# Performance work log

Hardware: AMD Instinct MI355X
Metric: run time of the kernel (lower is better)

Reference implementation:

```python
"""Two layers of a hybrid streaming encoder trunk (Hymba-style parallel head groups:
forgetting-attention heads + RG-LRU channel groups, then a squared-ReLU MLP), run for
two request groups that share every parameter array.

Inputs
  x_prompt   (BATCH, SEQ, D_MODEL)          first SEQ frames of BATCH new streams (positions 0..SEQ-1)
  x_sample   (DEC_BATCH, DEC_SEQ, D_MODEL)  next DEC_SEQ frames of DEC_BATCH running streams
  cache_k    (DEPTH, DEC_BATCH, PAST_LEN, N_HEADS, HEAD_DIM)  QK-normed keys of the past frames
  cache_v    (DEPTH, DEC_BATCH, PAST_LEN, N_HEADS, HEAD_DIM)  values of the past frames
  cache_logf (DEPTH, DEC_BATCH, PAST_LEN, N_HEADS)            per-row, per-head log forget value
  state_h    (DEPTH, DEC_BATCH, LRU_WIDTH)                    RG-LRU hidden state
  state_conv (DEPTH, DEC_BATCH, CONV_W - 1, LRU_WIDTH)        last conv input rows
  + weights (leading DEPTH axis).

Output tuple
  (y_prompt   (BATCH, SEQ, D_MODEL),
   y_sample   (DEC_BATCH, DEC_SEQ, D_MODEL),
   k_prompt   (DEPTH, BATCH, SEQ, N_HEADS, HEAD_DIM),
   v_prompt   (DEPTH, BATCH, SEQ, N_HEADS, HEAD_DIM),
   logf_prompt(DEPTH, BATCH, SEQ, N_HEADS),
   h_prompt   (DEPTH, BATCH, LRU_WIDTH),
   conv_prompt(DEPTH, BATCH, CONV_W - 1, LRU_WIDTH),
   k_sample   (DEPTH, DEC_BATCH, DEC_SEQ, N_HEADS, HEAD_DIM),
   v_sample   (DEPTH, DEC_BATCH, DEC_SEQ, N_HEADS, HEAD_DIM),
   logf_sample(DEPTH, DEC_BATCH, DEC_SEQ, N_HEADS),
   h_sample   (DEPTH, DEC_BATCH, LRU_WIDTH),
   conv_sample(DEPTH, DEC_BATCH, CONV_W - 1, LRU_WIDTH))
"""
import math
import jax, jax.numpy as jnp
from jax import lax

D_MODEL = 1024
BATCH = 32
SEQ = 2048
DEPTH = 2
DEC_BATCH = 32
DEC_SEQ = 16
PAST_LEN = 1024

N_HEADS = 8
HEAD_DIM = 64
ATTN_WIDTH = N_HEADS * HEAD_DIM
LRU_WIDTH = D_MODEL - ATTN_WIDTH
LRU_BLOCKS = 8
LRU_BLOCK_DIM = LRU_WIDTH // LRU_BLOCKS
CONV_W = 4
RGLRU_C = 8.0
D_FF = 4 * D_MODEL
Q_BLOCK = 128
EPS = 1e-6
ATTN_SCALE = 1.0 / math.sqrt(HEAD_DIM)
SPLITS = (ATTN_WIDTH, 2 * ATTN_WIDTH, 3 * ATTN_WIDTH, 3 * ATTN_WIDTH + N_HEADS,
          3 * ATTN_WIDTH + N_HEADS + LRU_WIDTH)
IN_WIDTH = 3 * ATTN_WIDTH + N_HEADS + 2 * LRU_WIDTH


def rms_norm(x, g):
    xf = x.astype(jnp.float32)
    y = xf * lax.rsqrt(jnp.mean(xf * xf, axis=-1, keepdims=True) + EPS)
    return (y * g).astype(x.dtype)


def fox_attend(q, k, v, cq, ck, q_pos, k_pos):
    """q (B,Tq,H,Dh), k/v (B,Tk,H,Dh), cq (B,Tq,H), ck (B,Tk,H) cumulative log-forget.
    logit[t,s] = q_t.k_s/sqrt(d) + c_t - c_s  (= sum_{s<j<=t} log f_j), for s <= t."""
    s = jnp.einsum('bqhd,bkhd->bhqk', q, k, preferred_element_type=jnp.float32) * ATTN_SCALE
    s = s + jnp.transpose(cq, (0, 2, 1))[:, :, :, None] - jnp.transpose(ck, (0, 2, 1))[:, :, None, :]
    mask = k_pos[None, :] <= q_pos[:, None]
    s = jnp.where(mask[None, None], s, -jnp.inf)
    p = jax.nn.softmax(s, axis=-1).astype(v.dtype)
    return jnp.einsum('bhqk,bkhd->bqhd', p, v)


def fox_prompt(q, k, v, logf):
    B, T, H, Dh = q.shape
    c = jnp.cumsum(logf, axis=1)
    nb = T // Q_BLOCK
    qb = jnp.transpose(q.reshape(B, nb, Q_BLOCK, H, Dh), (1, 0, 2, 3, 4))
    cqb = jnp.transpose(c.reshape(B, nb, Q_BLOCK, H), (1, 0, 2, 3))
    posb = jnp.arange(T, dtype=jnp.int32).reshape(nb, Q_BLOCK)
    kpos = jnp.arange(T, dtype=jnp.int32)

    def one_block(args):
        qi, cqi, pi = args
        return fox_attend(qi, k, v, cqi, c, pi, kpos)

    out = lax.map(one_block, (qb, cqb, posb))
    return jnp.transpose(out, (1, 0, 2, 3, 4)).reshape(B, T, H, Dh)


def fox_sample(q, k, v, logf, k_past, v_past, logf_past):
    P = k_past.shape[1]
    T = q.shape[1]
    k_all = jnp.concatenate([k_past.astype(k.dtype), k], axis=1)
    v_all = jnp.concatenate([v_past.astype(v.dtype), v], axis=1)
    c_all = jnp.cumsum(jnp.concatenate([logf_past.astype(jnp.float32), logf], axis=1), axis=1)
    q_pos = P + jnp.arange(T, dtype=jnp.int32)
    k_pos = jnp.arange(P + T, dtype=jnp.int32)
    return fox_attend(q, k_all, v_all, c_all[:, P:], c_all, q_pos, k_pos)


def causal_conv(x, buf, w, b):
    """x (B,T,W), buf (B,CONV_W-1,W) previous input rows, w (CONV_W,W), b (W,)."""
    T = x.shape[1]
    xp = jnp.concatenate([buf.astype(x.dtype), x], axis=1)
    y = sum(xp[:, j:j + T] * w[j] for j in range(CONV_W)) + b
    return y.astype(x.dtype), xp[:, -(CONV_W - 1):]


def rg_lru(x, h0, w_ga, b_ga, w_gx, b_gx, lam):
    """Real-gated linear recurrent unit. x (B,T,W), h0 (B,W)."""
    B, T, W = x.shape
    xb = x.reshape(B, T, LRU_BLOCKS, LRU_BLOCK_DIM)
    r = jax.nn.sigmoid((jnp.einsum('btnc,ncd->btnd', xb, w_ga).reshape(B, T, W) + b_ga).astype(jnp.float32))
    i = jax.nn.sigmoid((jnp.einsum('btnc,ncd->btnd', xb, w_gx).reshape(B, T, W) + b_gx).astype(jnp.float32))
    log_a = -RGLRU_C * r * jax.nn.softplus(-lam.astype(jnp.float32))
    a = jnp.exp(log_a)
    bterm = jnp.sqrt(-jnp.expm1(2.0 * log_a)) * (i * x.astype(jnp.float32))
    bterm = bterm.at[:, 0].add(a[:, 0] * h0.astype(jnp.float32))

    def combine(left, right):
        a1, b1 = left
        a2, b2 = right
        return a1 * a2, a2 * b1 + b2

    _, h = lax.associative_scan(combine, (a, bterm), axis=1)
    return h, h[:, -1]


def hybrid_layer(x, past, ln1, w_in, b_f, q_gain, k_gain, conv_w, conv_b, w_ga, b_ga,
                 w_gx, b_gx, lam, g_ao, g_lo, w_out, ln2, w_up, w_down):
    B, T, _ = x.shape
    h = rms_norm(x, ln1)
    proj = h @ w_in
    q, k, v, f, xr, yg = jnp.split(proj, SPLITS, axis=-1)
    q = rms_norm(q.reshape(B, T, N_HEADS, HEAD_DIM), q_gain)
    k = rms_norm(k.reshape(B, T, N_HEADS, HEAD_DIM), k_gain)
    v = v.reshape(B, T, N_HEADS, HEAD_DIM)
    logf = jax.nn.log_sigmoid((f + b_f).astype(jnp.float32))

    if past is None:
        attn = fox_prompt(q, k, v, logf)
        h0 = jnp.zeros((B, LRU_WIDTH), jnp.float32)
        conv_buf = jnp.zeros((B, CONV_W - 1, LRU_WIDTH), x.dtype)
    else:
        k_past, v_past, logf_past, h0, conv_buf = past
        attn = fox_sample(q, k, v, logf, k_past, v_past, logf_past)

    xc, new_conv = causal_conv(xr, conv_buf, conv_w, conv_b)
    hs, h_last = rg_lru(xc, h0, w_ga, b_ga, w_gx, b_gx, lam)
    lru_out = jax.nn.gelu(yg) * hs.astype(x.dtype)

    mixed = jnp.concatenate([rms_norm(attn.reshape(B, T, ATTN_WIDTH), g_ao),
                             rms_norm(lru_out, g_lo)], axis=-1)
    x = x + mixed @ w_out
    h2 = rms_norm(x, ln2)
    x = x + jnp.square(jax.nn.relu(h2 @ w_up)) @ w_down
    return x, (k, v, logf, h_last, new_conv)


def setup_inputs(seed: int = 0) -> dict:
    key = jax.random.key(seed)
    ks = jax.random.split(key, 32)
    f32 = jnp.float32
    nrm = lambda k, shape, s: jax.random.normal(k, shape, f32) * s
    u = jax.random.uniform(ks[14], (DEPTH, LRU_WIDTH), f32, 0.9, 0.999)
    return {
        "x_prompt": nrm(ks[0], (BATCH, SEQ, D_MODEL), 1.0),
        "x_sample": nrm(ks[1], (DEC_BATCH, DEC_SEQ, D_MODEL), 1.0),
        "cache_k": nrm(ks[2], (DEPTH, DEC_BATCH, PAST_LEN, N_HEADS, HEAD_DIM), 1.0),
        "cache_v": nrm(ks[3], (DEPTH, DEC_BATCH, PAST_LEN, N_HEADS, HEAD_DIM), 1.0),
        "cache_logf": jax.nn.log_sigmoid(3.0 + nrm(ks[4], (DEPTH, DEC_BATCH, PAST_LEN, N_HEADS), 1.0)),
        "state_h": nrm(ks[5], (DEPTH, DEC_BATCH, LRU_WIDTH), 0.5),
        "state_conv": nrm(ks[6], (DEPTH, DEC_BATCH, CONV_W - 1, LRU_WIDTH), 1.0),
        "ln1": 1.0 + nrm(ks[7], (DEPTH, D_MODEL), 0.02),
        "w_in": nrm(ks[8], (DEPTH, D_MODEL, IN_WIDTH), D_MODEL ** -0.5),
        "b_f": 3.0 + nrm(ks[9], (DEPTH, N_HEADS), 0.5),
        "q_gain": 1.0 + nrm(ks[10], (DEPTH, HEAD_DIM), 0.02),
        "k_gain": 1.0 + nrm(ks[11], (DEPTH, HEAD_DIM), 0.02),
        "conv_w": nrm(ks[12], (DEPTH, CONV_W, LRU_WIDTH), CONV_W ** -0.5),
        "conv_b": nrm(ks[13], (DEPTH, LRU_WIDTH), 0.02),
        "w_gate_a": nrm(ks[15], (DEPTH, LRU_BLOCKS, LRU_BLOCK_DIM, LRU_BLOCK_DIM), LRU_BLOCK_DIM ** -0.5),
        "b_gate_a": nrm(ks[16], (DEPTH, LRU_WIDTH), 0.1),
        "w_gate_x": nrm(ks[17], (DEPTH, LRU_BLOCKS, LRU_BLOCK_DIM, LRU_BLOCK_DIM), LRU_BLOCK_DIM ** -0.5),
        "b_gate_x": nrm(ks[18], (DEPTH, LRU_WIDTH), 0.1),
        "lru_lambda": jnp.log(u) - jnp.log1p(-u),
        "g_attn_out": 1.0 + nrm(ks[19], (DEPTH, ATTN_WIDTH), 0.02),
        "g_lru_out": 1.0 + nrm(ks[20], (DEPTH, LRU_WIDTH), 0.02),
        "w_out": nrm(ks[21], (DEPTH, D_MODEL, D_MODEL), D_MODEL ** -0.5),
        "ln2": 1.0 + nrm(ks[22], (DEPTH, D_MODEL), 0.02),
        "w_up": nrm(ks[23], (DEPTH, D_MODEL, D_FF), D_MODEL ** -0.5),
        "w_down": nrm(ks[24], (DEPTH, D_FF, D_MODEL), D_FF ** -0.5),
    }


def reference(x_prompt, x_sample, cache_k, cache_v, cache_logf, state_h, state_conv,
              ln1, w_in, b_f, q_gain, k_gain, conv_w, conv_b, w_gate_a, b_gate_a,
              w_gate_x, b_gate_x, lru_lambda, g_attn_out, g_lru_out, w_out, ln2, w_up, w_down):
    yp, ys = x_prompt, x_sample
    kp, vp, fp, hp, cp = [], [], [], [], []
    kss, vss, fss, hss, css = [], [], [], [], []
    for l in range(DEPTH):
        params = (ln1[l], w_in[l], b_f[l], q_gain[l], k_gain[l], conv_w[l], conv_b[l],
                  w_gate_a[l], b_gate_a[l], w_gate_x[l], b_gate_x[l], lru_lambda[l],
                  g_attn_out[l], g_lru_out[l], w_out[l], ln2[l], w_up[l], w_down[l])
        yp, (k1, v1, f1, h1, c1) = hybrid_layer(yp, None, *params)
        ys, (k2, v2, f2, h2, c2) = hybrid_layer(
            ys, (cache_k[l], cache_v[l], cache_logf[l], state_h[l], state_conv[l]), *params)
        kp.append(k1); vp.append(v1); fp.append(f1); hp.append(h1); cp.append(c1)
        kss.append(k2); vss.append(v2); fss.append(f2); hss.append(h2); css.append(c2)
    return (yp, ys,
            jnp.stack(kp), jnp.stack(vp), jnp.stack(fp), jnp.stack(hp), jnp.stack(cp),
            jnp.stack(kss), jnp.stack(vss), jnp.stack(fss), jnp.stack(hss), jnp.stack(css))
```

## Files before the change

kernel.hip:

```cpp
#include <hip/hip_runtime.h>
#include <hip/hip_cooperative_groups.h>
#include <hip/hip_bf16.h>
#include <cstdio>
#include <cstdint>
#include <cmath>
namespace cg = cooperative_groups;

constexpr int DM_ = 1024, NB_ = 32, T_ = 2048, DB_ = 32, DT_ = 16, PAST_ = 1024, NH_ = 8, HD_ = 64, AW_ = 512, LW_ = 512, FF_ = 4096, DEPTH_ = 2;
constexpr int MP_ = NB_ * T_;
constexpr int MS_ = DB_ * DT_;
constexpr int M_ = MP_ + MS_;
constexpr int NIN_ = 2816;
constexpr int INW_ = 2568;
constexpr float EPS_ = 1e-6f;
constexpr float LOG2E_ = 1.4426950408889634f;
constexpr float C2_ = 0.125f * 1.4426950408889634f;

namespace pg8 {
#define PG8_LAS __attribute__((address_space(3)))
typedef unsigned short bf16_t;
typedef short bf16x8 __attribute__((ext_vector_type(8)));
typedef float f32x4 __attribute__((ext_vector_type(4)));
typedef unsigned u32x4 __attribute__((ext_vector_type(4)));
constexpr int BM = 256, BK = 64, HALF = 128, HTB = HALF * BK * 2  , STAGE_BYTES = 8 * HTB, NXCD = 8, WGM = 8;

__host__ __device__ __forceinline__ int lds_byte(int r, int c) { const int st = (r >> 4) * 2 + (c >> 5), rr = r & 15, cc = c & 31, ob = rr * 64 + cc * 2; return st * 1024 + (ob ^ (((ob >> 9) & 1) << 5)); }
__host__ __device__ __forceinline__ void stage_rc(int b, int& R, int& C) { const int st = b / 1024, sb = b % 1024, swz = sb ^ (((sb >> 9) & 1) << 5); R = (st >> 1) * 16 + swz / 64; C = (st & 1) * 32 + (swz % 64) / 2; }
__host__ __device__ __forceinline__ int perm32(int rho) { const int n = rho >> 4, i = rho & 15; return 8 * (i >> 2) + 4 * n + (i & 3); }

struct Unit { int pm, pn; };
struct Gemm { const bf16_t* A; const bf16_t* Bt; int M, N, K; };

struct StaticOrder {
    int nM, nN, nwg, G, c;
    __host__ __device__ void init(int M, int N, int G_, int c_) { nM = M / BM; nN = N / BM; nwg = nM * nN; G = G_; c = c_; }
    __host__ __device__ bool next(int i, Unit& u) const {
        const long L = (long)i * G + c; if (L >= nwg) return false;
        int wgid = (int)L; { const int q = nwg / NXCD, r = nwg % NXCD, xcd = wgid % NXCD, off = wgid / NXCD; wgid = (xcd < r ? xcd * (q + 1) : r * (q + 1) + (xcd - r) * q) + off; }
        const int nig = WGM * nN, gid = wgid / nig, fm = gid * WGM, gsz = (nM - fm) < WGM ? (nM - fm) : WGM;
        u.pm = fm + ((wgid % nig) % gsz); u.pn = (wgid % nig) / gsz; return true;
    }
    __device__ __forceinline__ void a_ready(const Unit&) const {}
    __device__ __forceinline__ void done(const Unit&) const {}
};

__device__ __forceinline__ unsigned cvt_pk_bf16(float lo, float hi) { unsigned r; asm volatile("v_cvt_pk_bf16_f32 %0, %1, %2" : "=v"(r) : "v"(lo), "v"(hi)); return r; }

typedef float f32x2 __attribute__((ext_vector_type(2)));
__device__ __forceinline__ float gelu_tanh(float x) {
    const float u = 0.7978845608028654f * (x + 0.044715f * x * x * x);
    const float e = __builtin_amdgcn_exp2f(-2.0f * 1.4426950408889634f * u);
    return x * __builtin_amdgcn_rcpf(1.0f + e);
}
__device__ __forceinline__ float log_sigmoid_f(float z) { return fminf(z, 0.f) - log1pf(__expf(-fabsf(z))); }

struct EpiIn {
    static constexpr bool PERM = true, AFTER_DRAIN = false;
    bf16_t* act; float* out; size_t slot; int l; const float *ss, *qg, *kg, *bfp;
    __device__ __forceinline__ void operator()(const f32x4 (&acc)[2][2][4][2], const Unit& u, int wr, int wc, int fr, int fq) const {
        const int kind = u.pn >> 1;
        const bool samp = u.pm >= (65536 / 256);
        const int colb = (u.pn & 1) * 256 + 64 * wc + 8 * fq;
        f32x4 g[2][2];
#pragma unroll
        for (int bj = 0; bj < 2; ++bj)
#pragma unroll
            for (int n = 0; n < 2; ++n) {
                g[bj][n] = (f32x4){1.f, 1.f, 1.f, 1.f};
                if (kind == 0) g[bj][n] = *(const f32x4*)(qg + 32 * bj + 8 * fq + 4 * n) * (0.125f * 1.4426950408889634f);
                if (kind == 1) g[bj][n] = *(const f32x4*)(kg + 32 * bj + 8 * fq + 4 * n);
            }
        float rsv[2][4];
#pragma unroll
        for (int ai = 0; ai < 2; ++ai)
#pragma unroll
            for (int m = 0; m < 4; ++m) rsv[ai][m] = ss[u.pm * BM + ai * HALF + wr * 64 + m * 16 + fr];
#pragma unroll
        for (int ai = 0; ai < 2; ++ai)
#pragma unroll
            for (int m = 0; m < 4; ++m) {
                const int row = u.pm * BM + ai * HALF + wr * 64 + m * 16 + fr;
                const float rs = __builtin_amdgcn_rsqf(rsv[ai][m] * (1.0f / 1024.0f) + 1e-6f);
                f32x4 v[2][2];
#pragma unroll
                for (int bj = 0; bj < 2; ++bj)
#pragma unroll
                    for (int n = 0; n < 2; ++n) v[bj][n] = acc[ai][bj][m][n] * rs;
                if (kind <= 1) {
                    float s = 0.f;
#pragma unroll
                    for (int bj = 0; bj < 2; ++bj)
#pragma unroll
                        for (int n = 0; n < 2; ++n) { const f32x4 x = v[bj][n]; s += (x[0] * x[0] + x[1] * x[1]) + (x[2] * x[2] + x[3] * x[3]); }
                    s += __shfl_xor(s, 16); s += __shfl_xor(s, 32);
                    const float inv = __builtin_amdgcn_rsqf(s * (1.0f / 64.0f) + 1e-6f);
#pragma unroll
                    for (int bj = 0; bj < 2; ++bj)
#pragma unroll
                        for (int n = 0; n < 2; ++n) v[bj][n] = v[bj][n] * inv * g[bj][n];
                }
                if (kind == 5) {
                    if (wc == 0 && fq == 0) {
                        float* lf = out + (samp ? (size_t)204079104 + (size_t)l * 4096 + (size_t)(row - 65536) * 8 : (size_t)201850880 + (size_t)l * 524288 + (size_t)row * 8);
#pragma unroll
                        for (int n = 0; n < 2; ++n) { const f32x4 b = *(const f32x4*)(bfp + 4 * n); f32x4 o;
#pragma unroll
                            for (int j = 0; j < 4; ++j) o[j] = log_sigmoid_f(v[0][n][j] + b[j]);
                            *(f32x4*)(lf + 4 * n) = o; }
                    }
                } else {
                    if (kind == 4) {
#pragma unroll
                        for (int bj = 0; bj < 2; ++bj)
#pragma unroll
                            for (int n = 0; n < 2; ++n)
#pragma unroll
                                for (int j = 0; j < 4; ++j) v[bj][n][j] = gelu_tanh(v[bj][n][j]);
                    }
                    bf16_t* rowp = act + (size_t)kind * slot + (size_t)row * 512 + colb;
#pragma unroll
                    for (int bj = 0; bj < 2; ++bj) { u32x4 w; w.x = cvt_pk_bf16(v[bj][0][0], v[bj][0][1]); w.y = cvt_pk_bf16(v[bj][0][2], v[bj][0][3]); w.z = cvt_pk_bf16(v[bj][1][0], v[bj][1][1]); w.w = cvt_pk_bf16(v[bj][1][2], v[bj][1][3]);
                        *(u32x4*)(rowp + 32 * bj) = w; }
                    if (kind == 1 || kind == 2) {
                        const size_t ob = samp ? (size_t)203030528 + (size_t)(kind - 1) * 524288 + (size_t)l * 262144 + (size_t)(row - 65536) * 512
                                               : (size_t)67633152 + (size_t)(kind - 1) * 67108864 + (size_t)l * 33554432 + (size_t)row * 512;
                        float* op = out + ob + colb;
#pragma unroll
                        for (int bj = 0; bj < 2; ++bj)
#pragma unroll
                            for (int n = 0; n < 2; ++n) *(f32x4*)(op + 32 * bj + 4 * n) = v[bj][n];
                    }
                }
            }
    }
};

struct EpiRes {
    static constexpr bool PERM = true, AFTER_DRAIN = false;
    const float* xin_p; const float* xin_s; float* yout; bf16_t* xb; float* ssacc; int wb;
    __device__ __forceinline__ void operator()(const f32x4 (&acc)[2][2][4][2], const Unit& u, int wr, int wc, int fr, int fq) const {
        const bool samp = u.pm >= (65536 / 256);
        const int col0 = u.pn * BM + wc * 32 + 8 * fq;
        const float* xbase = samp ? xin_s + (size_t)(u.pm * BM - 65536) * 1024 : xin_p + (size_t)(u.pm * BM) * 1024;
#pragma unroll
        for (int ai = 0; ai < 2; ++ai) {
            f32x4 pre[4][2][2];
#pragma unroll
            for (int m = 0; m < 4; ++m) { const float* xr_ = xbase + (size_t)(ai * HALF + wr * 64 + m * 16 + fr) * 1024 + col0;
#pragma unroll
                for (int bj = 0; bj < 2; ++bj) { pre[m][bj][0] = *(const f32x4*)(xr_ + bj * HALF); pre[m][bj][1] = *(const f32x4*)(xr_ + bj * HALF + 4); } }
#pragma unroll
            for (int m = 0; m < 4; ++m) {
                const int row = u.pm * BM + ai * HALF + wr * 64 + m * 16 + fr;
                float* yr = yout + (size_t)row * 1024;
                float s = 0.f;
#pragma unroll
                for (int bj = 0; bj < 2; ++bj) {
                    const f32x4 x0 = pre[m][bj][0] + acc[ai][bj][m][0];
                    const f32x4 x1 = pre[m][bj][1] + acc[ai][bj][m][1];
                    *(f32x4*)(yr + col0 + bj * HALF) = x0; *(f32x4*)(yr + col0 + bj * HALF + 4) = x1;
                    if (wb) {
                        s += (x0[0] * x0[0] + x0[1] * x0[1]) + (x0[2] * x0[2] + x0[3] * x0[3]) + (x1[0] * x1[0] + x1[1] * x1[1]) + (x1[2] * x1[2] + x1[3] * x1[3]);
                        u32x4 w; w.x = cvt_pk_bf16(x0[0], x0[1]); w.y = cvt_pk_bf16(x0[2], x0[3]); w.z = cvt_pk_bf16(x1[0], x1[1]); w.w = cvt_pk_bf16(x1[2], x1[3]);
                        *(u32x4*)(xb + (size_t)row * 1024 + col0 + bj * HALF) = w;
                    }
                }
                if (wb) { s += __shfl_xor(s, 16); s += __shfl_xor(s, 32); if (fq == 0) atomicAdd(ssacc + row, s); }
            }
            asm volatile("" ::: "memory");
        }
    }
};

struct EpiUp {
    static constexpr bool PERM = true, AFTER_DRAIN = false;
    bf16_t* H; const float* ss;
    __device__ __forceinline__ void operator()(const f32x4 (&acc)[2][2][4][2], const Unit& u, int wr, int wc, int fr, int fq) const {
        const int col0 = u.pn * BM + wc * 32 + 8 * fq;
        float rsv[2][4];
#pragma unroll
        for (int ai = 0; ai < 2; ++ai)
#pragma unroll
            for (int m = 0; m < 4; ++m) rsv[ai][m] = ss[u.pm * BM + ai * HALF + wr * 64 + m * 16 + fr];
#pragma unroll
        for (int ai = 0; ai < 2; ++ai)
#pragma unroll
            for (int m = 0; m < 4; ++m) {
                const int row = u.pm * BM + ai * HALF + wr * 64 + m * 16 + fr;
                const float rs = __builtin_amdgcn_rsqf(rsv[ai][m] * (1.0f / 1024.0f) + 1e-6f);
                bf16_t* hr = H + (size_t)row * 4096 + col0;
#pragma unroll
                for (int bj = 0; bj < 2; ++bj) {
                    f32x4 x0 = acc[ai][bj][m][0] * rs, x1 = acc[ai][bj][m][1] * rs;
#pragma unroll
                    for (int j = 0; j < 4; ++j) { const float a = fmaxf(x0[j], 0.f), b = fmaxf(x1[j], 0.f); x0[j] = a * a; x1[j] = b * b; }
                    u32x4 w; w.x = cvt_pk_bf16(x0[0], x0[1]); w.y = cvt_pk_bf16(x0[2], x0[3]); w.z = cvt_pk_bf16(x1[0], x1[1]); w.w = cvt_pk_bf16(x1[2], x1[3]);
                    *(u32x4*)(hr + bj * HALF) = w;
                }
            }
    }
};

template <class Epi, class Sched, bool ALIGN_EPI = false, bool SP2 = false, bool HEADPERM = false>
__device__ __forceinline__ void gemm_phase(PG8_LAS unsigned char* lds, const Gemm g, const Sched& S, const Epi& E) {
    int tid_l = threadIdx.x; asm volatile("" : "+v"(tid_l)); const int tid = tid_l, wid = __builtin_amdgcn_readfirstlane(tid >> 6), lane = tid & 63, wr = wid >> 2, wc = wid & 3, fr = lane & 15, fq = lane >> 4;
    const int K = g.K, nt = K / BK;
    unsigned voffA[2], voffB[2];
#pragma unroll
    for (int i = 0; i < 2; ++i) { int R, C; stage_rc(tid * 16 + i * 8192, R, C); const int Rb0 = Epi::PERM ? ((R & ~31) + perm32(R & 31)) : R; const int Rb = HEADPERM ? (64 * (Rb0 >> 5) + (Rb0 & 31)) : Rb0;
        voffA[i] = (unsigned)(R * K + C) * 2u; voffB[i] = (unsigned)(Rb * K + C) * 2u; }
    const size_t kstep = (size_t)(BK * 2);
    const size_t hstep = (size_t)HALF * K * 2;
    const size_t tstep = 2 * hstep; const size_t hstepB = HEADPERM ? (size_t)32 * K * 2 : hstep;
    const unsigned ldsw = (unsigned)wid * 1024u;
    const int aoff = lds_byte(wr * 64 + fr, fq * 8), boff = lds_byte(wc * 32 + fr, fq * 8);
#define PG8_SA(b, h) (((b) * 2 + (h)) * HTB)
#define PG8_SB(b, h) ((4 + (b) * 2 + (h)) * HTB)
#define PG8_STAGE(bufoff, gbase, voff) do { _Pragma("unroll") for (int _i = 0; _i < 2; ++_i) \
        __builtin_amdgcn_global_load_lds((const unsigned*)((const char*)(gbase) + (voff)[_i]), (PG8_LAS unsigned*)(lds + (bufoff) + ldsw + _i * 8192), 16, 0, 0); } while (0)
#define PG8_LDA(dst, b, h) do { _Pragma("unroll") for (int m = 0; m < 4; ++m) _Pragma("unroll") for (int k = 0; k < 2; ++k) dst[m][k] = *(const PG8_LAS bf16x8*)(lds + PG8_SA(b, h) + aoff + m * 2048 + k * 1024); } while (0)
#define PG8_LDB(dst, b, h) do { _Pragma("unroll") for (int n = 0; n < 2; ++n) _Pragma("unroll") for (int k = 0; k < 2; ++k) dst[n][k] = *(const PG8_LAS bf16x8*)(lds + PG8_SB(b, h) + boff + n * 2048 + k * 1024); } while (0)
#define PG8_MMA(ai, bj, At, Bt) do { __builtin_amdgcn_s_setprio(1); _Pragma("unroll") for (int m = 0; m < 4; ++m) _Pragma("unroll") for (int n = 0; n < 2; ++n) _Pragma("unroll") for (int k = 0; k < 2; ++k) \
        acc[ai][bj][m][n] = __builtin_amdgcn_mfma_f32_16x16x32_bf16(Bt[n][k], At[m][k], acc[ai][bj][m][n], 0, 0, 0); __builtin_amdgcn_s_setprio(0); } while (0)
#define PG8_WAIT_V(n) asm volatile("s_waitcnt vmcnt(" #n ")" ::: "memory")
#define PG8_WAIT_L(n) asm volatile("s_waitcnt lgkmcnt(" #n ")" ::: "memory")
#define PG8_BAR __builtin_amdgcn_s_barrier()
#define PG8_SCHED __builtin_amdgcn_sched_barrier(0)
    Unit cur, nxt; int ui = 0;
    if (!S.next(0, cur)) return;
    f32x4 acc[2][2][4][2];
#pragma unroll
    for (int a = 0; a < 2; ++a)
#pragma unroll
        for (int b = 0; b < 2; ++b)
#pragma unroll
            for (int m = 0; m < 4; ++m)
#pragma unroll
                for (int n = 0; n < 2; ++n) acc[a][b][m][n] = (f32x4){0.f, 0.f, 0.f, 0.f};
    bf16x8 At[4][2], B0[2][2], B1[2][2];
    const char* cA = (const char*)g.A + (size_t)cur.pm * tstep; const char* cB = (const char*)g.Bt + (size_t)cur.pn * tstep;
    S.a_ready(cur);
    if constexpr (SP2) {
        PG8_STAGE(PG8_SB(0, 0), cB, voffB); PG8_STAGE(PG8_SB(0, 1), cB + hstepB, voffB); PG8_STAGE(PG8_SA(0, 0), cA, voffA); PG8_STAGE(PG8_SA(0, 1), cA + hstep, voffA);
        if (wr == 1) PG8_BAR;
        PG8_WAIT_V(2); PG8_BAR;
        PG8_STAGE(PG8_SB(1, 0), cB + kstep, voffB); PG8_STAGE(PG8_SA(1, 0), cA + kstep, voffA); PG8_STAGE(PG8_SB(1, 1), cB + hstepB + kstep, voffB);
        PG8_WAIT_V(6); PG8_BAR;
    } else {
        PG8_STAGE(PG8_SB(0, 0), cB, voffB); PG8_STAGE(PG8_SA(0, 0), cA, voffA); PG8_STAGE(PG8_SB(0, 1), cB + hstepB, voffB); PG8_STAGE(PG8_SA(0, 1), cA + hstep, voffA);
        if (wr == 1) PG8_BAR;
        PG8_WAIT_V(4); PG8_BAR;
        PG8_STAGE(PG8_SB(1, 0), cB + kstep, voffB); PG8_STAGE(PG8_SA(1, 0), cA + kstep, voffA); PG8_STAGE(PG8_SB(1, 1), cB + hstepB + kstep, voffB);
        PG8_WAIT_V(6); PG8_BAR;
    }
    for (;;) {
        const bool has_next = S.next(ui + 1, nxt);
        const char* nA = has_next ? (const char*)g.A + (size_t)nxt.pm * tstep : cA; const char* nB = has_next ? (const char*)g.Bt + (size_t)nxt.pn * tstep : cB;
        for (int t = 0; t < nt; t += 2) {
            const bool last = (t == nt - 2);
            const char* a1 = cA + (size_t)(t + 1) * kstep;
            const char* a2 = last ? nA : cA + (size_t)(t + 2) * kstep; const char* b2 = last ? nB : cB + (size_t)(t + 2) * kstep;
            const char* a3 = a2 + kstep; const char* b3 = b2 + kstep;
            if (last && has_next) S.a_ready(nxt);
            if constexpr (SP2) {
            PG8_LDB(B0, 0, 0); PG8_LDB(B1, 0, 1); PG8_SCHED; PG8_LDA(At, 0, 0); PG8_STAGE(PG8_SA(1, 1), a1 + hstep, voffA);
            PG8_WAIT_V(8); PG8_WAIT_L(0); PG8_BAR; PG8_MMA(0, 0, At, B0); PG8_MMA(0, 1, At, B1); PG8_BAR; PG8_SCHED;
            PG8_LDA(At, 0, 1); PG8_STAGE(PG8_SB(0, 0), b2, voffB); PG8_STAGE(PG8_SB(0, 1), b2 + hstepB, voffB); PG8_STAGE(PG8_SA(0, 0), a2, voffA);
            PG8_WAIT_V(8); PG8_WAIT_L(0); PG8_BAR; PG8_MMA(1, 0, At, B0); PG8_MMA(1, 1, At, B1); PG8_BAR; PG8_SCHED;
            PG8_LDB(B0, 1, 0); PG8_LDB(B1, 1, 1); PG8_SCHED; PG8_LDA(At, 1, 0); PG8_STAGE(PG8_SA(0, 1), a2 + hstep, voffA);
            PG8_WAIT_V(8); PG8_WAIT_L(0); PG8_BAR; PG8_MMA(0, 0, At, B0); PG8_MMA(0, 1, At, B1); PG8_BAR; PG8_SCHED;
            PG8_LDA(At, 1, 1); PG8_STAGE(PG8_SB(1, 0), b3, voffB); PG8_STAGE(PG8_SB(1, 1), b3 + hstepB, voffB); PG8_STAGE(PG8_SA(1, 0), a3, voffA);
            PG8_WAIT_V(8); PG8_WAIT_L(0); PG8_BAR; PG8_MMA(1, 0, At, B0); PG8_MMA(1, 1, At, B1); PG8_BAR; PG8_SCHED;
            } else {
            PG8_LDB(B0, 0, 0); PG8_SCHED; PG8_LDA(At, 0, 0); PG8_STAGE(PG8_SA(1, 1), a1 + hstep, voffA);
            PG8_WAIT_L(8); PG8_BAR; PG8_WAIT_L(0); PG8_MMA(0, 0, At, B0); PG8_BAR; PG8_SCHED;
            PG8_LDB(B1, 0, 1); PG8_STAGE(PG8_SB(0, 0), b2, voffB);
            PG8_BAR; PG8_WAIT_L(0); PG8_MMA(0, 1, At, B1); PG8_BAR;
            PG8_LDA(At, 0, 1); PG8_STAGE(PG8_SA(0, 0), a2, voffA);
            PG8_BAR; PG8_WAIT_L(0); PG8_MMA(1, 0, At, B0); PG8_BAR; PG8_SCHED;
            PG8_STAGE(PG8_SB(0, 1), b2 + hstepB, voffB);
            PG8_WAIT_V(6); PG8_BAR; PG8_MMA(1, 1, At, B1); PG8_BAR;
            PG8_LDB(B0, 1, 0); PG8_SCHED; PG8_LDA(At, 1, 0); PG8_STAGE(PG8_SA(0, 1), a2 + hstep, voffA);
            PG8_WAIT_L(8); PG8_BAR; PG8_WAIT_L(0); PG8_MMA(0, 0, At, B0); PG8_BAR; PG8_SCHED;
            PG8_LDB(B1, 1, 1); PG8_STAGE(PG8_SB(1, 0), b3, voffB);
            PG8_BAR; PG8_WAIT_L(0); PG8_MMA(0, 1, At, B1); PG8_BAR;
            PG8_LDA(At, 1, 1); PG8_STAGE(PG8_SA(1, 0), a3, voffA);
            PG8_BAR; PG8_WAIT_L(0); PG8_MMA(1, 0, At, B0); PG8_BAR; PG8_SCHED;
            PG8_STAGE(PG8_SB(1, 1), b3 + hstepB, voffB);
            PG8_WAIT_V(6); PG8_BAR; PG8_MMA(1, 1, At, B1); PG8_BAR;
            }
        }
        if constexpr (ALIGN_EPI) { if (wr == 0) PG8_BAR; }
        if constexpr (!Epi::AFTER_DRAIN) { E(acc, cur, wr, wc, fr, fq); S.done(cur); }
        if (!has_next) break;
#pragma unroll
        for (int a = 0; a < 2; ++a)
#pragma unroll
            for (int b = 0; b < 2; ++b)
#pragma unroll
                for (int m = 0; m < 4; ++m)
#pragma unroll
                    for (int n = 0; n < 2; ++n) acc[a][b][m][n] = (f32x4){0.f, 0.f, 0.f, 0.f};
        cur = nxt; cA = nA; cB = nB; ++ui;
        if constexpr (ALIGN_EPI) { if (wr == 1) PG8_BAR; }
    }
    PG8_WAIT_V(0);
    if constexpr (!ALIGN_EPI) { if (wr == 0) PG8_BAR; }
    PG8_BAR;
    if constexpr (Epi::AFTER_DRAIN) { E.fused(acc, cur, wr, wc, fr, fq, lds, wid, lane); S.done(cur); }
#undef PG8_SA
#undef PG8_SB
#undef PG8_STAGE
#undef PG8_LDA
#undef PG8_LDB
#undef PG8_MMA
#undef PG8_WAIT_V
#undef PG8_WAIT_L
#undef PG8_BAR
#undef PG8_SCHED
}
}

#include <hip/hip_bf16.h>
#include <cmath>
namespace attn_body {
using bf16=__hip_bfloat16;
using bf16x8=__attribute__((ext_vector_type(8)))short;
using s16x4=__attribute__((ext_vector_type(4)))short;
using f32x16=__attribute__((ext_vector_type(16)))float;
using u32x4=__attribute__((ext_vector_type(4)))unsigned;
constexpr int BATCH=32,NHEAD=8,SEQ=2048,D=64,DM=NHEAD*D;
constexpr int NW=8,QBLK=32,QB=QBLK*NW,KVBLK=64,NQB=SEQ/QB;
constexpr int ATTN_PITCH=DM, ATTN_UNIT_ROWS=QB;
__device__ __forceinline__ int crow(int r,int hi){return (r&3)+8*(r>>2)+4*hi;}
#define SBAR() __builtin_amdgcn_sched_barrier(0)
__device__ __forceinline__ void cmask(f32x16&p0,f32x16&p1,int jb,int qrel,int hi){
  const float NEG=-INFINITY; int kb=64*jb+4*hi;
  #pragma unroll
  for(int r=0;r<16;++r){int kv=kb+(r&3)+8*(r>>2); if(kv>qrel)p0[r]=NEG; if(kv+32>qrel)p1[r]=NEG;}
}

constexpr int NSLOT=3, SLOTB=8192;
constexpr int LDS_K=0, LDS_V=NSLOT*SLOTB, LDS_WS=2*NSLOT*SLOTB, LDS_OST=LDS_WS+NW*64*4, LDS_CB=LDS_OST+NW*4096, LDS_BYTES=LDS_CB+SEQ*4;
constexpr float C2=0.125f*1.4426950408889634f;
__device__ __forceinline__ void glds16(const void*gsrc,unsigned lds_dst){unsigned keep;
  asm volatile("s_mov_b32 %0, m0\n\ts_mov_b32 m0, %2\n\ts_nop 0\n\tglobal_load_lds_dwordx4 %1, off\n\ts_mov_b32 m0, %0":"=&s"(keep):"v"(gsrc),"s"(lds_dst):"memory");}
__device__ __forceinline__ float max3f(float a,float b,float c){float r;asm("v_max3_f32 %0, %1, %2, %3":"=v"(r):"v"(a),"v"(b),"v"(c));return r;}
__device__ __forceinline__ float max2f(float a,float b){float r;asm("v_max_f32_e32 %0, %1, %2":"=v"(r):"v"(a),"v"(b));return r;}
__device__ __forceinline__ float fadd_s(float a,float b){float r;asm("v_add_f32_e32 %0, %1, %2":"=v"(r):"v"(a),"v"(b));return r;}
__device__ __forceinline__ float fsub_s(float a,float b){float r;asm("v_sub_f32_e32 %0, %1, %2":"=v"(r):"v"(a),"v"(b));return r;}
typedef float f32x2_t __attribute__((ext_vector_type(2))); typedef __bf16 bf16x2_t __attribute__((ext_vector_type(2)));
__device__ __forceinline__ unsigned cvtpk_s(float lo,float hi){f32x2_t v={lo,hi};bf16x2_t b=__builtin_convertvector(v,bf16x2_t);return __builtin_bit_cast(unsigned,b);}
#define WAIT_BAR(N) asm volatile("s_waitcnt vmcnt(" #N ") lgkmcnt(0)\n\ts_barrier":::"memory")

__device__ __forceinline__ void qkt(f32x16&p0,f32x16&p1,const char*Kslot,const bf16x8*qr,int r32,int hi){
  const char*kb=Kslot+hi*1024+r32*16;
  #pragma unroll
  for(int d0=0;d0<4;++d0){
    const bf16x8 b0=*reinterpret_cast<const bf16x8*>(kb+d0*2048);
    const bf16x8 b1=*reinterpret_cast<const bf16x8*>(kb+d0*2048+512);
    {p0=__builtin_amdgcn_mfma_f32_32x32x16_bf16(b0,qr[d0],p0,0,0,0);p1=__builtin_amdgcn_mfma_f32_32x32x16_bf16(b1,qr[d0],p1,0,0,0);}}
}
typedef __attribute__((address_space(3))) const char* lds_cptr;
typedef float f32x4_t __attribute__((ext_vector_type(4)));
typedef __attribute__((address_space(3))) const f32x4_t* lds_f4p;
typedef short v4i16_t __attribute__((ext_vector_type(4)));
__device__ __forceinline__ void kload8(bf16x8*kf,lds_cptr kp){
  kf[0]=*(const __attribute__((address_space(3))) bf16x8*)(kp);      kf[1]=*(const __attribute__((address_space(3))) bf16x8*)(kp+512);
  kf[2]=*(const __attribute__((address_space(3))) bf16x8*)(kp+2048); kf[3]=*(const __attribute__((address_space(3))) bf16x8*)(kp+2560);
  kf[4]=*(const __attribute__((address_space(3))) bf16x8*)(kp+4096); kf[5]=*(const __attribute__((address_space(3))) bf16x8*)(kp+4608);
  kf[6]=*(const __attribute__((address_space(3))) bf16x8*)(kp+6144); kf[7]=*(const __attribute__((address_space(3))) bf16x8*)(kp+6656);
}
__device__ __forceinline__ void kload2(bf16x8*kf,lds_cptr kp,int j){ kf[2*j]=*(const __attribute__((address_space(3))) bf16x8*)(kp+j*2048); kf[2*j+1]=*(const __attribute__((address_space(3))) bf16x8*)(kp+j*2048+512); }
__device__ __forceinline__ s16x4 vtr(lds_cptr p){ return __builtin_bit_cast(s16x4,__builtin_amdgcn_ds_read_tr16_b64_v4i16((__attribute__((address_space(3))) v4i16_t*)p)); }
__device__ __forceinline__ float rowmax(const f32x16&p0,const f32x16&p1){
  float a=max3f(p0[0],p0[1],p1[0]),b=max3f(p0[2],p0[3],p1[1]);a=max3f(a,p1[2],p1[3]);
  #pragma unroll
  for(int r=4;r<16;r+=4){a=max3f(a,p0[r],p0[r+1]);b=max3f(b,p0[r+2],p0[r+3]);a=max3f(a,p1[r],p1[r+1]);b=max3f(b,p1[r+2],p1[r+3]);}
  const float m=max2f(a,b);
  auto rr=__builtin_amdgcn_permlane32_swap(__float_as_uint(m),__float_as_uint(m),false,false);
  return max2f(__uint_as_float(rr[0]),__uint_as_float(rr[1]));
}
__device__ __forceinline__ void pv(f32x16*o,int vb,bf16x8 pa0,bf16x8 pa1,bf16x8 pa2,bf16x8 pa3){
  #pragma unroll
  for(int d0=0;d0<2;++d0){s16x4 lo[4],hi[4];
    #pragma unroll
    for(int ks=0;ks<4;++ks){
      asm volatile("ds_read_b64_tr_b16 %0,%1 offset:%c2":"=&v"(lo[ks]):"v"(vb),"i"(d0*4096+ks*1024):"memory");
      asm volatile("ds_read_b64_tr_b16 %0,%1 offset:%c2":"=&v"(hi[ks]):"v"(vb),"i"(d0*4096+ks*1024+512):"memory");}
    asm volatile("s_waitcnt lgkmcnt(0)":::"memory");SBAR();
    #define PK(k) (bf16x8){lo[k][0],lo[k][1],lo[k][2],lo[k][3],hi[k][0],hi[k][1],hi[k][2],hi[k][3]}
    o[d0]=__builtin_amdgcn_mfma_f32_32x32x16_bf16(pa0,PK(0),o[d0],0,0,0);
    o[d0]=__builtin_amdgcn_mfma_f32_32x32x16_bf16(pa1,PK(1),o[d0],0,0,0);
    o[d0]=__builtin_amdgcn_mfma_f32_32x32x16_bf16(pa2,PK(2),o[d0],0,0,0);
    o[d0]=__builtin_amdgcn_mfma_f32_32x32x16_bf16(pa3,PK(3),o[d0],0,0,0);
    #undef PK
  }
}

#ifndef ATTN_STORE16
#define ATTN_STORE16(p,v) (*(u32x4*)(p)=(v))
#endif
template<int THRL> __device__ __forceinline__ void attn_unit(int b,int h,int qb,const bf16*Q,const bf16*__restrict__ K,const bf16*__restrict__ V,bf16*O,const float*cbg,char*shm){
  int tid_l=threadIdx.x; asm volatile("":"+v"(tid_l)); const int tid=tid_l,lane=tid&63,r32=lane&31,hi=lane>>5; const int wid=__builtin_amdgcn_readfirstlane(tid>>6);
  const long rowbase=(long)b*SEQ; const int q0=qb*QB;
  const bf16*Qw=Q+(rowbase+q0+wid*QBLK)*DM+h*D;
  const bf16*Kh=K+rowbase*DM+h*D,*Vh=V+rowbase*DM+h*D;
  const unsigned lds0=(unsigned)(uintptr_t)shm;
  float*wsf=(float*)(shm+LDS_WS)+wid*64;
  const bf16*ksrc=Kh+(long)lane*DM+wid*8;
  const bf16*vsrc=Vh+(long)(16*(wid&3)+(lane>>2))*DM+(wid>>2)*32+(lane&3)*8;
  const unsigned kdst=lds0+LDS_K+wid*1024, vdst=lds0+LDS_V+wid*1024;
  #define DMA_K(t,slot) glds16(ksrc+(long)(t)*KVBLK*DM,(unsigned)__builtin_amdgcn_readfirstlane(kdst+(slot)))
  #define DMA_V(t,slot) glds16(vsrc+(long)(t)*KVBLK*DM,(unsigned)__builtin_amdgcn_readfirstlane(vdst+(slot)))
  const int vb0=(int)(lds0+LDS_V)+((lane>>4)&1)*32+(lane&3)*8+(4*hi+((lane&15)>>2))*64;
  const char*Kbase=shm+LDS_K; bf16x8 kf[8];
  const lds_cptr shm3=(lds_cptr)shm; const lds_cptr kp0=shm3+LDS_K+hi*1024+r32*16; const lds_cptr vp0=shm3+LDS_V+((lane>>4)&1)*32+(lane&3)*8+(4*hi+((lane&15)>>2))*64;
  const int NT=(q0+QB)/KVBLK;
  { const f32x4_t cv_=*reinterpret_cast<const f32x4_t*>(cbg+4*tid); *(__attribute__((address_space(3))) f32x4_t*)((lds_cptr)shm+LDS_CB+16*tid)=cv_; }
  const lds_f4p cb4=(lds_f4p)((lds_cptr)shm+LDS_CB);
  #define BINIT(P0,P1,t) do{ const lds_f4p bp_=cb4+((t)*16+hi); _Pragma("unroll") for(int g_=0;g_<4;++g_){ const f32x4_t b0_=bp_[2*g_], b1_=bp_[2*g_+8]; \
      P0[4*g_]=b0_[0]-mhat; P0[4*g_+1]=b0_[1]-mhat; P0[4*g_+2]=b0_[2]-mhat; P0[4*g_+3]=b0_[3]-mhat; \
      P1[4*g_]=b1_[0]-mhat; P1[4*g_+1]=b1_[1]-mhat; P1[4*g_+2]=b1_[2]-mhat; P1[4*g_+3]=b1_[3]-mhat; } }while(0)
  DMA_K(0,0);DMA_V(0,0);DMA_K(1,SLOTB);
  bf16x8 qr[4];
  #pragma unroll
  for(int d0=0;d0<4;++d0)qr[d0]=*reinterpret_cast<const bf16x8*>(&Qw[(long)r32*DM+d0*16+hi*8]);
  float mhat=0.f,l_reg=0.f;f32x16 o[2];o[0]=f32x16{};o[1]=f32x16{};
  const int qrel=wid*QBLK+r32;
  #define CMASK(P0,P1,t) do{int jb_=(t)-(NT-4); if(jb_>=0)cmask(P0,P1,jb_,qrel,hi);}while(0)
  bool resc=false;
  #define START(P0,P1) do{ const float rm=rowmax(P0,P1); resc=false; \
    { const float dl=rm; mhat=fadd_s(mhat,dl); \
      _Pragma("unroll") for(int r=0;r<16;++r){P0[r]=fsub_s(P0[r],dl);P1[r]=fsub_s(P1[r],dl);} \
      } \
    _Pragma("unroll") for(int r=0;r<16;++r)P0[r]=__builtin_amdgcn_exp2f(P0[r]); }while(0)
  #define RESC() do{ if(resc){ asm volatile("s_waitcnt lgkmcnt(0)":::"memory"); \
      _Pragma("unroll") for(int d_=0;d_<2;++d_) _Pragma("unroll") for(int r=0;r<16;++r)o[d_][r]*=wsf[crow(r,hi)]; } }while(0)
  f32x16 pA0,pA1,pB0,pB1;
  int sl_prev=0,sl_cur=0,sl_next=SLOTB;
  #define ROT() do{sl_prev=sl_cur;sl_cur=sl_next;sl_next=(sl_next==(NSLOT-1)*SLOTB)?0:sl_next+SLOTB;}while(0)
  DMA_K(2,2*SLOTB);
  WAIT_BAR(3);
  BINIT(pA0,pA1,0); qkt(pA0,pA1,Kbase,qr,r32,hi);asm volatile("s_nop 15\n\ts_nop 7":"+v"(pA0),"+v"(pA1));CMASK(pA0,pA1,0);
  START(pA0,pA1);
  _Pragma("unroll") for(int r=0;r<16;++r)pA1[r]=__builtin_amdgcn_exp2f(pA1[r]);
  WAIT_BAR(0);
  DMA_K(3,0);DMA_V(1,SLOTB);
  ROT();
  kload8(kf,kp0+sl_cur);
  WAIT_BAR(2);
  s16x4 vlo[8],vhi[8]; u32x4 pw0,pw1,pw2,pw3;
  #define PKW(P,B) cvtpk_s(P[B],P[B+1])
  #define PAF(k) __builtin_bit_cast(bf16x8,pw##k)
  #define VFR(i) (bf16x8){vlo[i][0],vlo[i][1],vlo[i][2],vlo[i][3],vhi[i][0],vhi[i][1],vhi[i][2],vhi[i][3]}
  #define PIN(x) asm volatile("":"+v"(x))
  #define MX3(a,b,c) __builtin_fmaxf(__builtin_fmaxf((a),(b)),(c))
  #define GAPA(MF,A0,A1,A2,A3,W0,W1,PW) do{ MF; sacc+=A0; sacc+=A1; sacc+=A2; sacc+=A3; PIN(sacc); W0; W1; PIN(PW); SBAR(); }while(0)
  #define EX(v) __builtin_amdgcn_exp2f(v)
  #define GAPB(MF,X,B) do{ MF; X[B]=EX(X[B]); X[B+1]=EX(X[B+1]); X[B+2]=EX(X[B+2]); X[B+3]=EX(X[B+3]); PIN(X); SBAR(); }while(0)
  #define VRD(i) do{ vlo[i]=vtr(vp_+(((i)>>2)*4096+((i)&3)*1024)); vhi[i]=vtr(vp_+(((i)>>2)*4096+((i)&3)*1024+512)); }while(0)
  #define KRD(G,j) do{ if(G){ kload2(kf,kp0+sl_next,j); SBAR(); } }while(0)
  #define STEP(C0,C1,P0,P1,t,GK,GV,GL) do{ BINIT(C0,C1,t); SBAR(); \
    const lds_cptr vp_=vp0+sl_prev; \
    VRD(0); SBAR(); float sacc=(P0[0]+P0[1]); \
    GAPA(C0=__builtin_amdgcn_mfma_f32_32x32x16_bf16(kf[0],qr[0],C0,0,0,0), P0[2],P0[3],P0[4],P0[5],     pw0[0]=PKW(P0,0), pw0[1]=PKW(P0,2), pw0); \
    VRD(4); SBAR(); GAPA(C1=__builtin_amdgcn_mfma_f32_32x32x16_bf16(kf[1],qr[0],C1,0,0,0), P0[6],P0[7],P0[8],P0[9],     pw0[2]=PKW(P0,4), pw0[3]=PKW(P0,6), pw0); \
    VRD(1); SBAR(); GAPA(C0=__builtin_amdgcn_mfma_f32_32x32x16_bf16(kf[2],qr[1],C0,0,0,0),   P0[10],P0[11],P0[12],P0[13], pw1[0]=PKW(P0,8), pw1[1]=PKW(P0,10), pw1); \
    VRD(5); SBAR(); GAPA(C1=__builtin_amdgcn_mfma_f32_32x32x16_bf16(kf[3],qr[1],C1,0,0,0),   P0[14],P0[15],P1[0],P1[1],   pw1[2]=PKW(P0,12),pw1[3]=PKW(P0,14), pw1); \
    VRD(2); SBAR(); GAPA(C0=__builtin_amdgcn_mfma_f32_32x32x16_bf16(kf[4],qr[2],C0,0,0,0),   P1[2],P1[3],P1[4],P1[5],     pw2[0]=PKW(P1,0), pw2[1]=PKW(P1,2), pw2); \
    VRD(6); SBAR(); GAPA(C1=__builtin_amdgcn_mfma_f32_32x32x16_bf16(kf[5],qr[2],C1,0,0,0),   P1[6],P1[7],P1[8],P1[9],     pw2[2]=PKW(P1,4), pw2[3]=PKW(P1,6), pw2); \
    VRD(3); SBAR(); GAPA(C0=__builtin_amdgcn_mfma_f32_32x32x16_bf16(kf[6],qr[3],C0,0,0,0),   P1[10],P1[11],P1[12],P1[13], pw3[0]=PKW(P1,8), pw3[1]=PKW(P1,10), pw3); \
    VRD(7); SBAR(); GAPA(C1=__builtin_amdgcn_mfma_f32_32x32x16_bf16(kf[7],qr[3],C1,0,0,0),   P1[14],P1[15],0.f,0.f,       pw3[2]=PKW(P1,12),pw3[3]=PKW(P1,14), pw3); \
    l_reg+=sacc; \
    if(GK){DMA_K((t)+3,sl_cur);} if(GV){DMA_V((t)+1,sl_next);} \
    CMASK(C0,C1,t); \
    { float a=MX3(C0[0],C0[1],C1[0]),b=MX3(C0[2],C0[3],C1[1]); a=MX3(a,C1[2],C1[3]); \
      _Pragma("unroll") for(int r=4;r<16;r+=4){a=MX3(a,C0[r],C0[r+1]);b=MX3(b,C0[r+2],C0[r+3]);a=MX3(a,C1[r],C1[r+1]);b=MX3(b,C1[r+2],C1[r+3]);} \
      float rm=__builtin_fmaxf(a,b); { auto rr=__builtin_amdgcn_permlane32_swap(__float_as_uint(rm),__float_as_uint(rm),false,false); rm=__builtin_fmaxf(__uint_as_float(rr[0]),__uint_as_float(rr[1])); } \
      resc=false; \
      if(__builtin_expect(__any(rm>(float)THRL),0)){ const float dl=__builtin_fmaxf(rm,0.f); mhat+=dl; \
        _Pragma("unroll") for(int r=0;r<16;++r){C0[r]-=dl;C1[r]-=dl;} \
        const float f=__builtin_amdgcn_exp2f(-dl); l_reg*=f; if(hi==0)wsf[r32]=f; resc=true; } } \
    SBAR(); \
    GAPB(o[0]=__builtin_amdgcn_mfma_f32_32x32x16_bf16(PAF(0),VFR(0),o[0],0,0,0), C0,0); \
    GAPB(o[1]=__builtin_amdgcn_mfma_f32_32x32x16_bf16(PAF(0),VFR(4),o[1],0,0,0), C0,4); \
    KRD(GL,0); GAPB(o[0]=__builtin_amdgcn_mfma_f32_32x32x16_bf16(PAF(1),VFR(1),o[0],0,0,0), C0,8); \
    KRD(GL,1); GAPB(o[1]=__builtin_amdgcn_mfma_f32_32x32x16_bf16(PAF(1),VFR(5),o[1],0,0,0), C0,12); \
    KRD(GL,2); GAPB(o[0]=__builtin_amdgcn_mfma_f32_32x32x16_bf16(PAF(2),VFR(2),o[0],0,0,0), C1,0); \
    KRD(GL,3); GAPB(o[1]=__builtin_amdgcn_mfma_f32_32x32x16_bf16(PAF(2),VFR(6),o[1],0,0,0), C1,4); \
    GAPB(o[0]=__builtin_amdgcn_mfma_f32_32x32x16_bf16(PAF(3),VFR(3),o[0],0,0,0), C1,8); \
    GAPB(o[1]=__builtin_amdgcn_mfma_f32_32x32x16_bf16(PAF(3),VFR(7),o[1],0,0,0), C1,12); \
    }while(0)
  int t=1;
  #undef CMASK
  #define CMASK(P0,P1,t) do{}while(0)
  for(;t+5<NT;t+=2){
    STEP(pB0,pB1,pA0,pA1,t,true,true,true);     WAIT_BAR(2); RESC(); ROT();
    STEP(pA0,pA1,pB0,pB1,t+1,true,true,true);   WAIT_BAR(2); RESC(); ROT();
  }
  #undef CMASK
  #define CMASK(P0,P1,t) do{int jb_=(t)-(NT-4); if(jb_>=0)cmask(P0,P1,jb_,qrel,hi);}while(0)
  #define ENDW(tt) do{ if((tt)+3<NT){WAIT_BAR(2);} else if((tt)+2<NT){WAIT_BAR(1);} else {WAIT_BAR(0);} }while(0)
  for(;t+1<NT;t+=2){
    STEP(pB0,pB1,pA0,pA1,t,(t+3<NT),(t+1<NT),(t+1<NT));       ENDW(t);   RESC(); ROT();
    STEP(pA0,pA1,pB0,pB1,t+1,(t+4<NT),(t+2<NT),(t+2<NT));     ENDW(t+1); RESC(); ROT();
  }
  STEP(pB0,pB1,pA0,pA1,NT-1,false,false,false); RESC();
  { float sacc=pB0[0]+pB0[1]; _Pragma("unroll") for(int r=2;r<16;++r)sacc+=pB0[r]; _Pragma("unroll") for(int r=0;r<16;++r)sacc+=pB1[r]; l_reg+=sacc;
    pw0=(u32x4){PKW(pB0,0),PKW(pB0,2),PKW(pB0,4),PKW(pB0,6)};pw1=(u32x4){PKW(pB0,8),PKW(pB0,10),PKW(pB0,12),PKW(pB0,14)};pw2=(u32x4){PKW(pB1,0),PKW(pB1,2),PKW(pB1,4),PKW(pB1,6)};pw3=(u32x4){PKW(pB1,8),PKW(pB1,10),PKW(pB1,12),PKW(pB1,14)};
    SBAR(); pv(o,vb0+sl_cur,PAF(0),PAF(1),PAF(2),PAF(3)); }
  #undef PKW
  #undef PAF
  #undef VFR
  #undef PIN
  #undef MX3
  #undef GAPA
  #undef GAPB
  #undef EX
  #undef VRD
  #undef KRD
  #undef STEP
  #undef ENDW
  {auto rr=__builtin_amdgcn_permlane32_swap(__float_as_uint(l_reg),__float_as_uint(l_reg),false,false);l_reg=__uint_as_float(rr[0])+__uint_as_float(rr[1]);}
  if(hi==0)wsf[32+r32]=l_reg;asm volatile("s_waitcnt lgkmcnt(0)":::"memory");
  float rli[16];
  #pragma unroll
  for(int r=0;r<16;++r)rli[r]=__builtin_amdgcn_rcpf(wsf[32+crow(r,hi)]);
  bf16*Ow=O+(rowbase+q0+wid*QBLK)*DM+h*D;
  { bf16*stg=(bf16*)(shm+LDS_OST)+wid*2048;
    #pragma unroll
    for(int r=0;r<16;++r){const int orow=crow(r,hi);
      #pragma unroll
      for(int d0=0;d0<2;++d0)stg[orow*64+d0*32+r32]=__float2bfloat16(o[d0][r]*rli[r]);}
    asm volatile("s_waitcnt lgkmcnt(0)":::"memory");
    #pragma unroll
    for(int i=0;i<4;++i){const int row=i*8+(lane>>3),ch=lane&7; const u32x4 v=*(const u32x4*)(stg+row*64+ch*8); ATTN_STORE16(Ow+(long)row*DM+ch*8,v);} }
  asm volatile("s_waitcnt lgkmcnt(0)\n\ts_barrier":::"memory");
  #undef BINIT
  #undef DMA_K
  #undef DMA_V
  #undef CMASK
  #undef START
  #undef RESC
  #undef ROT
}
constexpr int ATTN_LDS_BYTES=LDS_BYTES;
#undef SBAR
#undef WAIT_BAR
}

#define LAS __attribute__((address_space(3)))
typedef unsigned short bf16;
typedef unsigned v4u __attribute__((ext_vector_type(4)));
typedef unsigned v2u __attribute__((ext_vector_type(2)));
typedef float f32x4 __attribute__((ext_vector_type(4)));
typedef short bf16x8 __attribute__((ext_vector_type(8)));
__device__ __forceinline__ unsigned f2bf(float f) { unsigned u = __builtin_bit_cast(unsigned, f); return (u + 0x7fffu + ((u >> 16) & 1u)) >> 16; }
__device__ __forceinline__ unsigned pk2(float lo, float hi) { return f2bf(lo) | (f2bf(hi) << 16); }
__device__ __forceinline__ float bf2f(unsigned b) { return __uint_as_float(b << 16); }
__device__ __forceinline__ float wave_sum(float v) {
#pragma unroll
    for (int o = 1; o < 64; o <<= 1) v += __shfl_xor(v, o);
    return v;
}
__device__ __forceinline__ float wave_max(float v) {
#pragma unroll
    for (int o = 1; o < 64; o <<= 1) v = fmaxf(v, __shfl_xor(v, o));
    return v;
}
__device__ __forceinline__ float sigm(float z) { return __builtin_amdgcn_rcpf(1.0f + __builtin_amdgcn_exp2f(-1.4426950408889634f * z)); }

constexpr size_t MiB = 1u << 20;
constexpr size_t WS_SS = 1 * MiB, WS_CB = 3 * MiB, WS_W = 8 * MiB, WS_WL = 24 * MiB, WS_XB = 64 * MiB, WS_ACT = 200 * MiB;
constexpr size_t SLOT = (size_t)M_ * 512 * 2;
constexpr size_t WS_END = WS_ACT + 8 * SLOT;
constexpr int LDS_BYTES = 147456;
constexpr int NPHASE = 15;
#ifndef PHMASK
#define PHMASK 0x3ff
#endif
#define PK(j) (((PHMASK) >> (j)) & 1)

constexpr size_t O_Y = 0, O_KP = 67633152, O_VP = 134742016, O_LFP = 201850880, O_HP = 202899456, O_CP = 202932224,
                 O_KS = 203030528, O_VS = 203554816, O_LFS = 204079104, O_HS = 204087296, O_CS = 204120064, O_END = 204218368;

struct Args { const float* in[25]; float* out; unsigned char* ws; int ph_lo, ph_hi; };

template <int MODE>
__device__ __forceinline__ void transpose_item(const float* W, int K, int Nsrc, const float* gain, const float* gain2, bf16* WT, LAS float* scr, int kb, int nb, int lane) {
    const int k0 = 64 * kb, n0 = 32 * nb;
    int sc = n0 + (lane & 31);
    if (MODE == 1) { const int r = sc; sc = r < 1536 ? r : (r < 2560 ? r + 8 : (r < 2568 ? r - 1024 : -1)); }
#pragma unroll 8
    for (int i = 0; i < 32; ++i) { const int kk = 2 * i + (lane >> 5); const int k = k0 + kk;
        float gsc = 1.f; if (gain) gsc = (gain2 && k >= 512) ? gain2[k - 512] : gain[k];
        scr[kk * 33 + (lane & 31)] = sc >= 0 ? W[(size_t)k * Nsrc + sc] * gsc : 0.f; }
    asm volatile("s_waitcnt lgkmcnt(0)" ::: "memory");
    const int c = lane & 7;
#pragma unroll
    for (int j = 0; j < 4; ++j) { const int n = (lane >> 3) + 8 * j; const LAS float* s = scr + (8 * c) * 33 + n;
        v4u o; o.x = pk2(s[0 * 33], s[1 * 33]); o.y = pk2(s[2 * 33], s[3 * 33]); o.z = pk2(s[4 * 33], s[5 * 33]); o.w = pk2(s[6 * 33], s[7 * 33]);
        *(v4u*)(WT + (size_t)(n0 + n) * K + k0 + 8 * c) = o; }
    asm volatile("s_waitcnt lgkmcnt(0)" ::: "memory");
}

struct LayerP {
    const float *conv_w, *conv_b, *wga, *bga, *wgx, *bgx, *lam, *state_h, *state_conv;
    const bf16 *XR, *YG; bf16* LRUO;
    float *h_p, *conv_p, *h_s, *conv_s;
};

__device__ __forceinline__ unsigned cvt1bf(float v) { unsigned r; asm volatile("v_cvt_pk_bf16_f32 %0, %1, %1" : "=v"(r) : "v"(v)); return r; }
__device__ __forceinline__ void lru_unit(LAS unsigned char* lds, const int tid, const LayerP& P, const int b, const int n, const bool samp) {
    LAS bf16* WT = (LAS bf16*)(lds);
    LAS float* xrS = (LAS float*)(lds + 18432);
    LAS float* xcS = (LAS float*)(lds + 35584);
    LAS bf16* xcB = (LAS bf16*)(lds + 51968);
    LAS float* aS = (LAS float*)(lds + 61184);
    LAS float* bS = (LAS float*)(lds + 77568);
    LAS float* sgA = (LAS float*)(lds + 93952);
    LAS float* sgB = (LAS float*)(lds + 96000);
    LAS float* hS = (LAS float*)(lds + 98048);
    LAS bf16* ygS = (LAS bf16*)(lds + 98304);
    LAS bf16* outS = (LAS bf16*)(lds + 106496);
    const int lane = tid & 63, w = tid >> 6;
    const int Tn = samp ? DT_ : T_; const int R0 = samp ? MP_ + b * DT_ : b * T_; const int ch0 = n * 64;
    for (int e = tid; e < 8192; e += 512) { const int c = e >> 7, j = e & 127;
        const float v = (j < 64) ? P.wga[(size_t)(ch0 + c) * 64 + j] : P.wgx[(size_t)(ch0 + c) * 64 + (j - 64)];
        WT[j * 72 + c] = (bf16)cvt1bf(v); }
    if (tid < 64) hS[tid] = samp ? P.state_h[b * 512 + ch0 + tid] : 0.f;
    const float cw0 = P.conv_w[0 * 512 + ch0 + lane], cw1 = P.conv_w[1 * 512 + ch0 + lane], cw2 = P.conv_w[2 * 512 + ch0 + lane], cw3 = P.conv_w[3 * 512 + ch0 + lane], cbb = P.conv_b[ch0 + lane];
    const int jt = w & 3, th = w >> 2, cm = 16 * jt + (lane & 15);
    const float ba = P.bga[ch0 + cm], bx = P.bgx[ch0 + cm];
    const float sp8 = 8.0f * LOG2E_ * log1pf(__expf(-P.lam[ch0 + cm]));
    __syncthreads();
    bf16x8 Ba[2], Bx[2];
#pragma unroll
    for (int ks = 0; ks < 2; ++ks) {
        Ba[ks] = *(const LAS bf16x8*)(WT + (16 * jt + (lane & 15)) * 72 + 32 * ks + 8 * (lane >> 4));
        Bx[ks] = *(const LAS bf16x8*)(WT + (64 + 16 * jt + (lane & 15)) * 72 + 32 * ks + 8 * (lane >> 4));
    }
    const int vr = tid >> 3, c8 = (tid & 7) * 8;
    const bf16* xrp = P.XR + (size_t)R0 * 512 + ch0 + c8; const bf16* ygp = P.YG + (size_t)R0 * 512 + ch0 + c8; bf16* lop = P.LRUO + (size_t)R0 * 512 + ch0 + c8;
    v4u xq, xq2, yq;
#define LRU_LOADX(T0) do { const int tau = (T0) + vr - 3; const v4u z_ = {0u, 0u, 0u, 0u}; \
        xq = (tau >= 0 && tau < Tn) ? *(const v4u*)(xrp + (size_t)tau * 512) : z_; \
        xq2 = (tid < 24 && tau + 64 < Tn) ? *(const v4u*)(xrp + (size_t)(tau + 64) * 512) : z_; \
        yq = ((T0) + vr < Tn) ? *(const v4u*)(ygp + (size_t)((T0) + vr) * 512) : z_; } while (0)
    LRU_LOADX(0);
    for (int t0 = 0; t0 < Tn; t0 += 64) {
        const int nvalid = (Tn - t0) < 64 ? (Tn - t0) : 64;
        { f32x4 lo_, hi_; lo_[0] = bf2f(xq[0] & 0xffffu); lo_[1] = bf2f(xq[0] >> 16); lo_[2] = bf2f(xq[1] & 0xffffu); lo_[3] = bf2f(xq[1] >> 16);
          hi_[0] = bf2f(xq[2] & 0xffffu); hi_[1] = bf2f(xq[2] >> 16); hi_[2] = bf2f(xq[3] & 0xffffu); hi_[3] = bf2f(xq[3] >> 16);
          *(LAS f32x4*)(xrS + vr * 64 + c8) = lo_; *(LAS f32x4*)(xrS + vr * 64 + c8 + 4) = hi_;
          if (tid < 24) { lo_[0] = bf2f(xq2[0] & 0xffffu); lo_[1] = bf2f(xq2[0] >> 16); lo_[2] = bf2f(xq2[1] & 0xffffu); lo_[3] = bf2f(xq2[1] >> 16);
              hi_[0] = bf2f(xq2[2] & 0xffffu); hi_[1] = bf2f(xq2[2] >> 16); hi_[2] = bf2f(xq2[3] & 0xffffu); hi_[3] = bf2f(xq2[3] >> 16);
              *(LAS f32x4*)(xrS + (64 + vr) * 64 + c8) = lo_; *(LAS f32x4*)(xrS + (64 + vr) * 64 + c8 + 4) = hi_; }
          *(LAS v4u*)(ygS + vr * 64 + c8) = yq; }
        if (samp && t0 == 0) { __syncthreads(); if (tid < 192) xrS[tid] = P.state_conv[(size_t)(b * 3 + w) * 512 + ch0 + lane]; }
        __syncthreads();
        if (t0 + 64 < Tn) LRU_LOADX(t0 + 64);
#pragma unroll
        for (int i = 0; i < 8; ++i) { const int t = w + 8 * i;
            const float v = cbb + cw0 * xrS[t * 64 + lane] + cw1 * xrS[(t + 1) * 64 + lane] + cw2 * xrS[(t + 2) * 64 + lane] + cw3 * xrS[(t + 3) * 64 + lane];
            xcS[t * 64 + lane] = v; xcB[t * 72 + lane] = (bf16)cvt1bf(v); }
        __syncthreads();
#pragma unroll
        for (int q = 0; q < 2; ++q) { const int tt = 2 * th + q; f32x4 da = {0.f, 0.f, 0.f, 0.f}, dx = {0.f, 0.f, 0.f, 0.f};
#pragma unroll
            for (int ks = 0; ks < 2; ++ks) { const bf16x8 A = *(const LAS bf16x8*)(xcB + (16 * tt + (lane & 15)) * 72 + 32 * ks + 8 * (lane >> 4));
                da = __builtin_amdgcn_mfma_f32_16x16x32_bf16(A, Ba[ks], da, 0, 0, 0); dx = __builtin_amdgcn_mfma_f32_16x16x32_bf16(A, Bx[ks], dx, 0, 0, 0); }
#pragma unroll
            for (int r = 0; r < 4; ++r) { const int t = 16 * tt + 4 * (lane >> 4) + r;
                const float rg = sigm(da[r] + ba), ig = sigm(dx[r] + bx); const float xc = xcS[t * 64 + cm];
                const float a = __builtin_amdgcn_exp2f(-sp8 * rg); const float bb = __builtin_amdgcn_sqrtf(fmaxf(1.0f - a * a, 0.f)) * ig * xc;
                aS[t * 64 + cm] = a; bS[t * 64 + cm] = bb; } }
        __syncthreads();
        float av[8], bv[8]; float Ac = 1.f, Bc = 0.f;
#pragma unroll
        for (int k = 0; k < 8; ++k) { av[k] = aS[(8 * w + k) * 64 + lane]; bv[k] = bS[(8 * w + k) * 64 + lane]; Bc = av[k] * Bc + bv[k]; Ac *= av[k]; }
        sgA[w * 64 + lane] = Ac; sgB[w * 64 + lane] = Bc;
        __syncthreads();
        float h = hS[lane];
        for (int s = 0; s < w; ++s) h = sgA[s * 64 + lane] * h + sgB[s * 64 + lane];
        float hfin = 0.f; const bool owner = ((nvalid - 1) >> 3) == w;
#pragma unroll
        for (int k = 0; k < 8; ++k) { const int t = 8 * w + k; h = av[k] * h + bv[k];
            const float g = bf2f((unsigned)ygS[t * 64 + lane]); outS[t * 64 + lane] = (bf16)cvt1bf(g * h);
            if (k == ((nvalid - 1) & 7)) hfin = h; }
        __syncthreads();
        if (owner) hS[lane] = hfin;
        if (vr < nvalid) *(v4u*)(lop + (size_t)(t0 + vr) * 512) = *(const LAS v4u*)(outS + vr * 64 + c8);
        if (t0 + 64 >= Tn) {
            float* ho = samp ? P.h_s : P.h_p; float* co = samp ? P.conv_s : P.conv_p;
            if (owner) ho[b * 512 + ch0 + lane] = hfin;
            if (tid < 192) co[(size_t)(b * 3 + w) * 512 + ch0 + lane] = xrS[(nvalid + w) * 64 + lane];
        }
    }
    __syncthreads();
#undef LRU_LOADX
}

__device__ __forceinline__ void cumsum_unit(LAS unsigned char* lds, const int tid, const float* lf  , float* cbo) {
    LAS float* wt = (LAS float*)lds;
    const int lane = tid & 63, w = tid >> 6;
    float v[4];
#pragma unroll
    for (int i = 0; i < 4; ++i) v[i] = lf[(size_t)(4 * tid + i) * 8];
    const float s = (v[0] + v[1]) + (v[2] + v[3]); float inc = s;
#pragma unroll
    for (int o = 1; o < 64; o <<= 1) { const float y = __shfl_up(inc, o); if (lane >= o) inc += y; }
    if (lane == 63) wt[w] = inc;
    __syncthreads();
    float off = 0.f; for (int i = 0; i < w; ++i) off += wt[i];
    float c = off + inc - s; f32x4 o;
#pragma unroll
    for (int i = 0; i < 4; ++i) { c += v[i]; o[i] = -c * LOG2E_; }
    *(f32x4*)(cbo + 4 * tid) = o;
    __syncthreads();
}

struct SampP { const bf16* Q; bf16* O; const float *ck, *cv, *clf, *ks, *vs, *lfs; };
__device__ __forceinline__ void sattn_unit(LAS unsigned char* lds, const int tid, const SampP& P, const int b, const int h) {
    constexpr int NK = PAST_ + DT_, SP = 1064;
    LAS float* cbs = (LAS float*)(lds);
    LAS float* S = (LAS float*)(lds + 4352);
    LAS float* red = (LAS float*)(lds + 72448);
    LAS float* wt = (LAS float*)(lds + 105216);
    const int lane = tid & 63, w = tid >> 6, l15 = lane & 15, l4 = lane >> 4;
    {
        float v[3];
#pragma unroll
        for (int i = 0; i < 3; ++i) { const int j = 3 * tid + i; v[i] = 0.f;
            if (j < PAST_) v[i] = P.clf[((size_t)b * PAST_ + j) * 8 + h]; else if (j < NK) v[i] = P.lfs[((size_t)b * DT_ + (j - PAST_)) * 8 + h]; }
        const float s = v[0] + v[1] + v[2]; float inc = s;
#pragma unroll
        for (int o = 1; o < 64; o <<= 1) { const float y = __shfl_up(inc, o); if (lane >= o) inc += y; }
        if (lane == 63) wt[w] = inc;
        __syncthreads();
        float off = 0.f; for (int i = 0; i < w; ++i) off += wt[i];
        float c = off + inc - s;
#pragma unroll
        for (int i = 0; i < 3; ++i) { const int j = 3 * tid + i; c += v[i]; if (j < NK) cbs[j] = -c * LOG2E_; }
    }
    __syncthreads();
    {
        const bf16* qrow = P.Q + (size_t)(MP_ + b * DT_ + l15) * 512 + h * 64;
        bf16x8 Qf[2];
#pragma unroll
        for (int ks = 0; ks < 2; ++ks) Qf[ks] = *(const bf16x8*)(qrow + 32 * ks + 8 * l4);
        for (int g = w; g < NK / 16; g += 8) {
            const int key = 16 * g + l15;
            const float* kp = key < PAST_ ? P.ck + (((size_t)b * PAST_ + key) * 8 + h) * 64 : P.ks + ((size_t)(b * DT_ + key - PAST_) * 512 + h * 64);
            f32x4 d = {0.f, 0.f, 0.f, 0.f};
#pragma unroll
            for (int ks = 0; ks < 2; ++ks) { const f32x4 k0 = *(const f32x4*)(kp + 32 * ks + 8 * l4), k1 = *(const f32x4*)(kp + 32 * ks + 8 * l4 + 4);
                v4u pk; pk.x = pk2(k0[0], k0[1]); pk.y = pk2(k0[2], k0[3]); pk.z = pk2(k1[0], k1[1]); pk.w = pk2(k1[2], k1[3]);
                d = __builtin_amdgcn_mfma_f32_16x16x32_bf16(Qf[ks], __builtin_bit_cast(bf16x8, pk), d, 0, 0, 0); }
            const float cbk = cbs[key];
#pragma unroll
            for (int r = 0; r < 4; ++r) { const int q = 4 * l4 + r; float s = d[r] + cbk; if (key - PAST_ > q) s = -INFINITY; S[q * SP + key] = s; }
        }
    }
    __syncthreads();
#pragma unroll
    for (int qq = 0; qq < 2; ++qq) { const int q = 2 * w + qq; float m = -INFINITY;
        for (int j = lane; j < NK; j += 64) m = fmaxf(m, S[q * SP + j]);
        m = wave_max(m); float sum = 0.f;
        for (int j = lane; j < NK; j += 64) { const float p = __builtin_amdgcn_exp2f(S[q * SP + j] - m); S[q * SP + j] = p; sum += p; }
        if (lane < 16) S[q * SP + NK + lane] = 0.f;
        sum = wave_sum(sum); if (lane == 0) wt[16 + q] = sum; }
    __syncthreads();
    {
        f32x4 acc[4];
#pragma unroll
        for (int dt = 0; dt < 4; ++dt) acc[dt] = (f32x4){0.f, 0.f, 0.f, 0.f};
        for (int ch = w; ch < 33; ch += 8) {
            const int key0 = 32 * ch + 8 * l4;
            const f32x4 p0 = *(const LAS f32x4*)(S + l15 * SP + key0), p1 = *(const LAS f32x4*)(S + l15 * SP + key0 + 4);
            v4u pp; pp.x = pk2(p0[0], p0[1]); pp.y = pk2(p0[2], p0[3]); pp.z = pk2(p1[0], p1[1]); pp.w = pk2(p1[2], p1[3]);
            const bf16x8 Pf = __builtin_bit_cast(bf16x8, pp);
            float vv[4][8];
#pragma unroll
            for (int jj = 0; jj < 8; ++jj) { int key = key0 + jj; key = key < NK ? key : NK - 1;
                const float* vp = key < PAST_ ? P.cv + (((size_t)b * PAST_ + key) * 8 + h) * 64 : P.vs + ((size_t)(b * DT_ + key - PAST_) * 512 + h * 64);
#pragma unroll
                for (int dt = 0; dt < 4; ++dt) vv[dt][jj] = vp[16 * dt + l15]; }
#pragma unroll
            for (int dt = 0; dt < 4; ++dt) { v4u pv_; pv_.x = pk2(vv[dt][0], vv[dt][1]); pv_.y = pk2(vv[dt][2], vv[dt][3]); pv_.z = pk2(vv[dt][4], vv[dt][5]); pv_.w = pk2(vv[dt][6], vv[dt][7]);
                acc[dt] = __builtin_amdgcn_mfma_f32_16x16x32_bf16(Pf, __builtin_bit_cast(bf16x8, pv_), acc[dt], 0, 0, 0); }
        }
#pragma unroll
        for (int dt = 0; dt < 4; ++dt)
#pragma unroll
            for (int r = 0; r < 4; ++r) red[(w * 16 + 4 * l4 + r) * 64 + 16 * dt + l15] = acc[dt][r];
    }
    __syncthreads();
#pragma unroll
    for (int i = 0; i < 2; ++i) { const int e = tid + 512 * i, q = e >> 6, d = e & 63; float s = 0.f;
#pragma unroll
        for (int ww = 0; ww < 8; ++ww) s += red[(ww * 16 + q) * 64 + d];
        s *= __builtin_amdgcn_rcpf(wt[16 + q]);
        P.O[(size_t)(MP_ + b * DT_ + q) * 512 + h * 64 + d] = (bf16)f2bf(s); }
    __syncthreads();
}

typedef const __attribute__((address_space(4))) Args* ArgsK;
#define PH_BEGIN() ArgsK A = ap; asm volatile("" : "+s"(A)); int tid = threadIdx.x; asm volatile("" : "+v"(tid)); \
    const int lane = tid & 63, wave = __builtin_amdgcn_readfirstlane(tid >> 6); (void)lane; (void)wave; \
    unsigned char* ws = A->ws; float* out = A->out; (void)out; \
    float* ssb = (float*)(ws + WS_SS); float* cbp = (float*)(ws + WS_CB); bf16* XB = (bf16*)(ws + WS_XB); (void)ssb; (void)cbp; (void)XB; \
    bf16* QO = (bf16*)(ws + WS_ACT); bf16* KB = (bf16*)(ws + WS_ACT + SLOT); bf16* VB = (bf16*)(ws + WS_ACT + 2 * SLOT); bf16* XRB = (bf16*)(ws + WS_ACT + 3 * SLOT); \
    bf16* YGB = (bf16*)(ws + WS_ACT + 4 * SLOT); bf16* LRUO = (bf16*)(ws + WS_ACT + 5 * SLOT); bf16* MIX = (bf16*)(ws + WS_ACT + 6 * SLOT); bf16* HB = (bf16*)(ws + WS_ACT); \
    (void)QO; (void)KB; (void)VB; (void)XRB; (void)YGB; (void)LRUO; (void)MIX; (void)HB; \
    const int gw = bid * 8 + wave, NGW = G * 8; (void)gw; (void)NGW;
#define LAYER_PTRS() bf16* wl = (bf16*)(ws + WS_W + (size_t)l * WS_WL); \
const bf16* win_t = wl; const bf16* wout_t = (const bf16*)((unsigned char*)wl + 6 * MiB); const bf16* wup_t = (const bf16*)((unsigned char*)wl + 8 * MiB); const bf16* wdn_t = (const bf16*)((unsigned char*)wl + 16 * MiB); \
float* kp = out + O_KP + (size_t)l * MP_ * 512; float* vp = out + O_VP + (size_t)l * MP_ * 512; float* lfp = out + O_LFP + (size_t)l * MP_ * 8; \
float* ksm = out + O_KS + (size_t)l * MS_ * 512; float* vsm = out + O_VS + (size_t)l * MS_ * 512; float* lfs = out + O_LFS + (size_t)l * MS_ * 8; \
    (void)win_t; (void)wout_t; (void)wup_t; (void)wdn_t; (void)kp; (void)vp; (void)lfp; (void)ksm; (void)vsm; (void)lfs;
__global__ void __launch_bounds__(512, 2) hymba_fwd(Args args_unused) {
    extern __shared__ __attribute__((aligned(16))) unsigned char lds_raw[];
    cg::grid_group grid = cg::this_grid();
    LAS unsigned char* lds = (LAS unsigned char*)lds_raw;
    const ArgsK ap = (ArgsK)__builtin_amdgcn_kernarg_segment_ptr();
    const int G = gridDim.x, bid = blockIdx.x;
    const int lo = ap->ph_lo, hi = ap->ph_hi;
#define IN(k) (lo <= (k) && (k) < hi)
#define SEAM(k) do { if (IN(k) && IN((k) + 1)) grid.sync(); } while (0)

    if (PK(0) && IN(0)) {
        PH_BEGIN();
        LAS float* scr = (LAS float*)(lds + wave * 16384);
        constexpr int I_IN = 16 * 88, I_OUT = 16 * 32, I_UP = 16 * 128, I_DN = 64 * 32, I_L = I_IN + I_OUT + I_UP + I_DN;
        for (int it = gw; it < 2 * I_L; it += NGW) {
            const int l = it / I_L; int r = it % I_L;
            bf16* wl = (bf16*)(ws + WS_W + (size_t)l * WS_WL);
            if (r < I_IN) { transpose_item<1>(A->in[8] + (size_t)l * 1024 * INW_, 1024, INW_, A->in[7] + l * 1024, nullptr, wl, scr, r / 88, r % 88, lane); continue; } r -= I_IN;
            if (r < I_OUT) { transpose_item<0>(A->in[21] + (size_t)l * 1024 * 1024, 1024, 1024, A->in[19] + l * 512, A->in[20] + l * 512, (bf16*)((unsigned char*)wl + 6 * MiB), scr, r / 32, r % 32, lane); continue; } r -= I_OUT;
            if (r < I_UP) { transpose_item<0>(A->in[23] + (size_t)l * 1024 * 4096, 1024, 4096, A->in[22] + l * 1024, nullptr, (bf16*)((unsigned char*)wl + 8 * MiB), scr, r / 128, r % 128, lane); continue; } r -= I_UP;
            transpose_item<0>(A->in[24] + (size_t)l * 4096 * 1024, 4096, 1024, nullptr, nullptr, (bf16*)((unsigned char*)wl + 16 * MiB), scr, r / 32, r % 32, lane);
        }
        for (int m0 = gw * 4; m0 < M_; m0 += NGW * 4) {
            f32x4 v[4][4];
#pragma unroll
            for (int r = 0; r < 4; ++r) { const int m = m0 + r; const float* xr = m < MP_ ? A->in[0] + (size_t)m * 1024 : A->in[1] + (size_t)(m - MP_) * 1024;
#pragma unroll
                for (int j = 0; j < 4; ++j) v[r][j] = *(const f32x4*)(xr + 256 * j + 4 * lane); }
#pragma unroll
            for (int r = 0; r < 4; ++r) { const int m = m0 + r; float s = 0.f;
#pragma unroll
                for (int j = 0; j < 4; ++j) s += (v[r][j][0] * v[r][j][0] + v[r][j][1] * v[r][j][1]) + (v[r][j][2] * v[r][j][2] + v[r][j][3] * v[r][j][3]);
                s = wave_sum(s);
#pragma unroll
                for (int j = 0; j < 4; ++j) { v2u o; o.x = pk2(v[r][j][0], v[r][j][1]); o.y = pk2(v[r][j][2], v[r][j][3]); *(v2u*)(XB + (size_t)m * 1024 + 256 * j + 4 * lane) = o; }
                if (lane == 0) { ssb[m] = s; ssb[M_ + m] = 0.f; ssb[2 * M_ + m] = 0.f; ssb[3 * M_ + m] = 0.f; } }
        }
    }
    SEAM(0);
#ifdef PROBE_SYNC
    for (int i_ = 0; i_ < 8; ++i_) grid.sync();
#endif

#pragma unroll 1
    for (int l = 0; l < DEPTH_; ++l) {
        const int pb = 1 + 7 * l;
        if (PK(1) && IN(pb)) {
            PH_BEGIN(); LAYER_PTRS();
            pg8::Gemm g{XB, win_t, M_, NIN_, 1024}; pg8::StaticOrder S; S.init(M_, NIN_, G, bid);
            pg8::EpiIn E{QO, out, SLOT / 2, l, ssb + (size_t)l * M_, A->in[10] + l * 64, A->in[11] + l * 64, A->in[9] + l * 8};
            pg8::gemm_phase<pg8::EpiIn, pg8::StaticOrder, true, true, true>(lds, g, S, E);
        }
        SEAM(pb);

        if (PK(2) && IN(pb + 1)) {
            PH_BEGIN(); LAYER_PTRS();
            LayerP P;
            P.conv_w = A->in[12] + l * 2048; P.conv_b = A->in[13] + l * 512; P.wga = A->in[14] + (size_t)l * 32768; P.bga = A->in[15] + l * 512;
            P.wgx = A->in[16] + (size_t)l * 32768; P.bgx = A->in[17] + l * 512; P.lam = A->in[18] + l * 512;
            P.state_h = A->in[5] + (size_t)l * DB_ * 512; P.state_conv = A->in[6] + (size_t)l * DB_ * 3 * 512;
            P.XR = XRB; P.YG = YGB; P.LRUO = LRUO;
            P.h_p = out + O_HP + (size_t)l * NB_ * 512; P.conv_p = out + O_CP + (size_t)l * NB_ * 3 * 512; P.h_s = out + O_HS + (size_t)l * DB_ * 512; P.conv_s = out + O_CS + (size_t)l * DB_ * 3 * 512;
            for (int u = bid; u < 256; u += G) lru_unit(lds, tid, P, u >> 3, u & 7, false);
#ifdef PROBE_LRU
            for (int u = bid; u < 256; u += G) lru_unit(lds, tid, P, u >> 3, u & 7, false);
#endif
            for (int u = bid; u < 256; u += G) lru_unit(lds, tid, P, u >> 3, u & 7, true);
            for (int u = bid; u < 256; u += G) cumsum_unit(lds, tid, lfp + (size_t)(u >> 3) * T_ * 8 + (u & 7), cbp + (size_t)u * T_);
        }
        SEAM(pb + 1);

        if (PK(3) && IN(pb + 2)) {
            PH_BEGIN(); LAYER_PTRS();
#ifdef PROBE_ATTN
            for (int u = bid; u < 256; u += G) {
#pragma unroll 1
                for (int qb = 7; qb >= 0; --qb)
                    attn_body::attn_unit<64>(u >> 3, u & 7, qb, (const attn_body::bf16*)QO, (const attn_body::bf16*)KB, (const attn_body::bf16*)VB, (attn_body::bf16*)MIX, cbp + (size_t)u * T_, (char*)lds_raw);
            }
#endif
            if (PK(8)) for (int u = bid; u < 256; u += G) {
#pragma unroll 1
                for (int qb = 7; qb >= 0; --qb)
                    attn_body::attn_unit<64>(u >> 3, u & 7, qb, (const attn_body::bf16*)QO, (const attn_body::bf16*)KB, (const attn_body::bf16*)VB, (attn_body::bf16*)QO, cbp + (size_t)u * T_, (char*)lds_raw);
            }
            SampP SPp{QO, QO, A->in[2] + (size_t)l * DB_ * PAST_ * 512, A->in[3] + (size_t)l * DB_ * PAST_ * 512, A->in[4] + (size_t)l * DB_ * PAST_ * 8, ksm, vsm, lfs};
            if (PK(9)) for (int u = bid; u < 256; u += G) sattn_unit(lds, tid, SPp, u >> 3, u & 7);
        }
        SEAM(pb + 2);

        if (PK(4) && IN(pb + 3)) {
            PH_BEGIN(); LAYER_PTRS();
            for (int m0 = gw * 4; m0 < M_; m0 += NGW * 4) {
                v4u a[4], c[4];
#pragma unroll
                for (int r = 0; r < 4; ++r) { a[r] = *(const v4u*)(QO + (size_t)(m0 + r) * 512 + 8 * lane); c[r] = *(const v4u*)(LRUO + (size_t)(m0 + r) * 512 + 8 * lane); }
#pragma unroll
                for (int r = 0; r < 4; ++r) { const int m = m0 + r;
                    float fa[8], fc[8]; float sa = 0.f, sc = 0.f;
#pragma unroll
                    for (int j = 0; j < 4; ++j) { fa[2 * j] = bf2f(a[r][j] & 0xffffu); fa[2 * j + 1] = bf2f(a[r][j] >> 16); fc[2 * j] = bf2f(c[r][j] & 0xffffu); fc[2 * j + 1] = bf2f(c[r][j] >> 16); }
#pragma unroll
                    for (int j = 0; j < 8; ++j) { sa += fa[j] * fa[j]; sc += fc[j] * fc[j]; }
                    sa = wave_sum(sa); sc = wave_sum(sc);
                    const float ra = 1.0f / sqrtf(sa * (1.0f / 512.0f) + EPS_), rc = 1.0f / sqrtf(sc * (1.0f / 512.0f) + EPS_);
                    v4u oa, oc;
#pragma unroll
                    for (int j = 0; j < 4; ++j) { oa[j] = pk2(fa[2 * j] * ra, fa[2 * j + 1] * ra); oc[j] = pk2(fc[2 * j] * rc, fc[2 * j + 1] * rc); }
                    *(v4u*)(MIX + (size_t)m * 1024 + 8 * lane) = oa; *(v4u*)(MIX + (size_t)m * 1024 + 512 + 8 * lane) = oc; }
            }
        }
        SEAM(pb + 3);

        if (PK(5) && IN(pb + 4)) {
            PH_BEGIN(); LAYER_PTRS();
            pg8::Gemm g{MIX, wout_t, M_, 1024, 1024}; pg8::StaticOrder S; S.init(M_, 1024, G, bid);
            pg8::EpiRes E{l == 0 ? A->in[0] : out, l == 0 ? A->in[1] : out + (size_t)MP_ * 1024, out, XB, ssb + (size_t)(2 + l) * M_, 1};
            pg8::gemm_phase<pg8::EpiRes, pg8::StaticOrder, true, true, false>(lds, g, S, E);
        }
        SEAM(pb + 4);

        if (PK(6) && IN(pb + 5)) {
            PH_BEGIN(); LAYER_PTRS();
            pg8::Gemm g{XB, wup_t, M_, FF_, 1024}; pg8::StaticOrder S; S.init(M_, FF_, G, bid);
            pg8::EpiUp E{HB, ssb + (size_t)(2 + l) * M_};
            pg8::gemm_phase<pg8::EpiUp, pg8::StaticOrder, true, true, false>(lds, g, S, E);
#ifdef PROBE_UP2
            pg8::gemm_phase<pg8::EpiUp, pg8::StaticOrder, true, true, false>(lds, g, S, E);
#endif
        }
        SEAM(pb + 5);

        if (PK(7) && IN(pb + 6)) {
            PH_BEGIN(); LAYER_PTRS();
            pg8::Gemm g{HB, wdn_t, M_, 1024, FF_}; pg8::StaticOrder S; S.init(M_, 1024, G, bid);
            pg8::EpiRes E{out, out + (size_t)MP_ * 1024, out, XB, ssb + (size_t)M_, l == 0 ? 1 : 0};
            pg8::gemm_phase<pg8::EpiRes, pg8::StaticOrder, true, true, false>(lds, g, S, E);
        }
        SEAM(pb + 6);
    }
#undef IN
#undef SEAM
}

extern "C" void kernel_launch(void* const* d_in, const int* in_sizes, int n_in, void* d_out, int out_size, void* d_ws, size_t ws_size, hipStream_t stream) {
    static int grid = 0;
    if (grid == 0) {
        if (n_in != 25 || (size_t)out_size != O_END || ws_size < WS_END) { fprintf(stderr, "kernel_launch: unexpected problem (n_in %d out %d ws %zu need %zu)\n", n_in, out_size, ws_size, (size_t)WS_END); grid = -1; return; }
        int dev = 0, cus = 0, per_cu = 0;
        hipGetDevice(&dev); hipDeviceGetAttribute(&cus, hipDeviceAttributeMultiprocessorCount, dev);
        if (hipFuncSetAttribute((const void*)hymba_fwd, hipFuncAttributeMaxDynamicSharedMemorySize, LDS_BYTES) != hipSuccess) { fprintf(stderr, "kernel_launch: hipFuncSetAttribute failed\n"); (void)hipGetLastError(); }
        if (hipOccupancyMaxActiveBlocksPerMultiprocessor(&per_cu, (const void*)hymba_fwd, 512, LDS_BYTES) != hipSuccess || per_cu < 1) { fprintf(stderr, "kernel_launch: occupancy query says %d\n", per_cu); per_cu = 1; (void)hipGetLastError(); }
        grid = cus * per_cu;
        fprintf(stderr, "kernel_launch: grid %d (cus %d x %d)\n", grid, cus, per_cu);
    }
    if (grid < 0) return;
    Args a{};
    for (int i = 0; i < 25; ++i) a.in[i] = (const float*)d_in[i];
    a.out = (float*)d_out; a.ws = (unsigned char*)d_ws; a.ph_lo = 0; a.ph_hi = NPHASE;
    void* kargs[] = {&a};
    hipError_t e = hipLaunchCooperativeKernel((const void*)hymba_fwd, dim3(grid), dim3(512), kargs, LDS_BYTES, stream);
    if (e != hipSuccess) fprintf(stderr, "kernel_launch: cooperative launch failed: %s (grid %d)\n", hipGetErrorString(e), grid);
}
```

Measured before the change: 4.863 ms.

## Replace grid sync with XCD-hierarchical barrier, split-K sample down-proj, move K/V fp32 writes

Replaces the cooperative grid.sync at phase seams with a two-level XCD-local plus top-level atomic barrier. It also moves the prompt K/V fp32 output writes out of the input-GEMM epilogue into the LRU phase, and computes the sample rows of the down projection with a 4-way split-K using atomic adds. For layer 1 it recomputes the sample-row bf16 copy and sum of squares before the input GEMM. These changes target barrier latency, epilogue store pressure and load imbalance on the small sample tail. The cost is atomic-add nondeterminism, a spin barrier with a timeout fallback, and extra reads in the LRU phase.

Measured after the change: 4.612 ms. 5.2% less time.

```diff
diff --git a/kernel.hip b/kernel.hip
--- a/kernel.hip
+++ b/kernel.hip
@@ -28,8 +28,8 @@
 __host__ __device__ __forceinline__ void stage_rc(int b, int& R, int& C) { const int st = b / 1024, sb = b % 1024, swz = sb ^ (((sb >> 9) & 1) << 5); R = (st >> 1) * 16 + swz / 64; C = (st & 1) * 32 + (swz % 64) / 2; }
 __host__ __device__ __forceinline__ int perm32(int rho) { const int n = rho >> 4, i = rho & 15; return 8 * (i >> 2) + 4 * n + (i & 3); }
 
-struct Unit { int pm, pn; };
-struct Gemm { const bf16_t* A; const bf16_t* Bt; int M, N, K; };
+struct Unit { int pm, pn, kb; };
+struct Gemm { const bf16_t* A; const bf16_t* Bt; int M, N, K, ldk; };
 
 struct StaticOrder {
     int nM, nN, nwg, G, c;
@@ -38,7 +38,7 @@
         const long L = (long)i * G + c; if (L >= nwg) return false;
         int wgid = (int)L; { const int q = nwg / NXCD, r = nwg % NXCD, xcd = wgid % NXCD, off = wgid / NXCD; wgid = (xcd < r ? xcd * (q + 1) : r * (q + 1) + (xcd - r) * q) + off; }
         const int nig = WGM * nN, gid = wgid / nig, fm = gid * WGM, gsz = (nM - fm) < WGM ? (nM - fm) : WGM;
-        u.pm = fm + ((wgid % nig) % gsz); u.pn = (wgid % nig) / gsz; return true;
+        u.pm = fm + ((wgid % nig) % gsz); u.pn = (wgid % nig) / gsz; u.kb = 0; return true;
     }
     __device__ __forceinline__ void a_ready(const Unit&) const {}
     __device__ __forceinline__ void done(const Unit&) const {}
@@ -121,7 +121,7 @@
 #pragma unroll
                     for (int bj = 0; bj < 2; ++bj) { u32x4 w; w.x = cvt_pk_bf16(v[bj][0][0], v[bj][0][1]); w.y = cvt_pk_bf16(v[bj][0][2], v[bj][0][3]); w.z = cvt_pk_bf16(v[bj][1][0], v[bj][1][1]); w.w = cvt_pk_bf16(v[bj][1][2], v[bj][1][3]);
                         *(u32x4*)(rowp + 32 * bj) = w; }
-                    if (kind == 1 || kind == 2) {
+                    if ((kind == 1 || kind == 2) && samp) {
                         const size_t ob = samp ? (size_t)203030528 + (size_t)(kind - 1) * 524288 + (size_t)l * 262144 + (size_t)(row - 65536) * 512
                                                : (size_t)67633152 + (size_t)(kind - 1) * 67108864 + (size_t)l * 33554432 + (size_t)row * 512;
                         float* op = out + ob + colb;
@@ -172,6 +172,30 @@
     }
 };
 
+struct SampSplitOrder {
+    int c;
+    __host__ __device__ bool next(int i, Unit& u) const { if (i != 0 || c >= 32) return false; u.pm = 256 + (c >> 4); u.pn = (c >> 2) & 3; u.kb = (c & 3) * 1024; return true; }
+    __device__ __forceinline__ void a_ready(const Unit&) const {}
+    __device__ __forceinline__ void done(const Unit&) const {}
+};
+struct EpiAtomic {
+    static constexpr bool PERM = true, AFTER_DRAIN = false;
+    float* yout;
+    __device__ __forceinline__ void operator()(const f32x4 (&acc)[2][2][4][2], const Unit& u, int wr, int wc, int fr, int fq) const {
+        const int col0 = u.pn * BM + wc * 32 + 8 * fq;
+#pragma unroll
+        for (int ai = 0; ai < 2; ++ai)
+#pragma unroll
+            for (int m = 0; m < 4; ++m) { float* yr = yout + (size_t)(u.pm * BM + ai * HALF + wr * 64 + m * 16 + fr) * 1024 + col0;
+#pragma unroll
+                for (int bj = 0; bj < 2; ++bj)
+#pragma unroll
+                    for (int n = 0; n < 2; ++n)
+#pragma unroll
+                        for (int j = 0; j < 4; ++j) atomicAdd(yr + bj * HALF + 4 * n + j, acc[ai][bj][m][n][j]); }
+    }
+};
+
 struct EpiUp {
     static constexpr bool PERM = true, AFTER_DRAIN = false;
     bf16_t* H; const float* ss;
@@ -204,7 +228,7 @@
 template <class Epi, class Sched, bool ALIGN_EPI = false, bool SP2 = false, bool HEADPERM = false>
 __device__ __forceinline__ void gemm_phase(PG8_LAS unsigned char* lds, const Gemm g, const Sched& S, const Epi& E) {
     int tid_l = threadIdx.x; asm volatile("" : "+v"(tid_l)); const int tid = tid_l, wid = __builtin_amdgcn_readfirstlane(tid >> 6), lane = tid & 63, wr = wid >> 2, wc = wid & 3, fr = lane & 15, fq = lane >> 4;
-    const int K = g.K, nt = K / BK;
+    const int K = g.ldk, nt = g.K / BK;
     unsigned voffA[2], voffB[2];
 #pragma unroll
     for (int i = 0; i < 2; ++i) { int R, C; stage_rc(tid * 16 + i * 8192, R, C); const int Rb0 = Epi::PERM ? ((R & ~31) + perm32(R & 31)) : R; const int Rb = HEADPERM ? (64 * (Rb0 >> 5) + (Rb0 & 31)) : Rb0;
@@ -238,7 +262,7 @@
 #pragma unroll
                 for (int n = 0; n < 2; ++n) acc[a][b][m][n] = (f32x4){0.f, 0.f, 0.f, 0.f};
     bf16x8 At[4][2], B0[2][2], B1[2][2];
-    const char* cA = (const char*)g.A + (size_t)cur.pm * tstep; const char* cB = (const char*)g.Bt + (size_t)cur.pn * tstep;
+    const char* cA = (const char*)g.A + (size_t)cur.pm * tstep + (size_t)cur.kb * 2; const char* cB = (const char*)g.Bt + (size_t)cur.pn * tstep + (size_t)cur.kb * 2;
     S.a_ready(cur);
     if constexpr (SP2) {
         PG8_STAGE(PG8_SB(0, 0), cB, voffB); PG8_STAGE(PG8_SB(0, 1), cB + hstepB, voffB); PG8_STAGE(PG8_SA(0, 0), cA, voffA); PG8_STAGE(PG8_SA(0, 1), cA + hstep, voffA);
@@ -255,7 +279,7 @@
     }
     for (;;) {
         const bool has_next = S.next(ui + 1, nxt);
-        const char* nA = has_next ? (const char*)g.A + (size_t)nxt.pm * tstep : cA; const char* nB = has_next ? (const char*)g.Bt + (size_t)nxt.pn * tstep : cB;
+        const char* nA = has_next ? (const char*)g.A + (size_t)nxt.pm * tstep + (size_t)nxt.kb * 2 : cA; const char* nB = has_next ? (const char*)g.Bt + (size_t)nxt.pn * tstep + (size_t)nxt.kb * 2 : cB;
         for (int t = 0; t < nt; t += 2) {
             const bool last = (t == nt - 2);
             const char* a1 = cA + (size_t)(t + 1) * kstep;
@@ -572,7 +596,7 @@
 __device__ __forceinline__ float sigm(float z) { return __builtin_amdgcn_rcpf(1.0f + __builtin_amdgcn_exp2f(-1.4426950408889634f * z)); }
 
 constexpr size_t MiB = 1u << 20;
-constexpr size_t WS_SS = 1 * MiB, WS_CB = 3 * MiB, WS_W = 8 * MiB, WS_WL = 24 * MiB, WS_XB = 64 * MiB, WS_ACT = 200 * MiB;
+constexpr size_t WS_BAR = 0, WS_SS = 1 * MiB, WS_CB = 3 * MiB, WS_W = 8 * MiB, WS_WL = 24 * MiB, WS_XB = 64 * MiB, WS_ACT = 200 * MiB;
 constexpr size_t SLOT = (size_t)M_ * 512 * 2;
 constexpr size_t WS_END = WS_ACT + 8 * SLOT;
 constexpr int LDS_BYTES = 147456;
@@ -605,9 +629,77 @@
     asm volatile("s_waitcnt lgkmcnt(0)" ::: "memory");
 }
 
+#define XB_TMO      128
+#define XB_XCNT(j)  (256  + 64 * (j))
+#define XB_XSUB(j)  (1280 + 64 * (j))
+#define XB_XGEN(j)  (2304 + 64 * (j))
+#define XB_TOP      3328
+#define XB_TOPGEN   3392
+#define XCD_BAR_WORDS 3456
+#define XB_SPIN_CAP (1u << 18)
+
+__device__ __forceinline__ unsigned xb_ld(unsigned* p)              { return __hip_atomic_load(p, __ATOMIC_RELAXED, __HIP_MEMORY_SCOPE_AGENT); }
+__device__ __forceinline__ unsigned xb_add(unsigned* p, unsigned v) { return __hip_atomic_fetch_add(p, v, __ATOMIC_RELAXED, __HIP_MEMORY_SCOPE_AGENT); }
+__device__ __forceinline__ unsigned xb_xcc_id() { return (unsigned)__builtin_amdgcn_s_getreg((3 << 11) | 20) & 0xFu; }
+#define XB_SPIN(cond, bar) do { unsigned _sp = 0; while (cond) { __builtin_amdgcn_s_sleep(1); \
+    if ((++_sp & 255u) == 0u) { if (xb_ld(&(bar)[XB_TMO])) break; if (_sp > XB_SPIN_CAP) { atomicAdd(&(bar)[XB_TMO], 1u); break; } } } } while (0)
+
+struct XcdBarrier {
+    unsigned* bar; unsigned x;
+    volatile LAS unsigned* st;
+};
+
+__device__ __forceinline__ XcdBarrier xcd_barrier_post(unsigned* bar, volatile LAS unsigned* st) {
+    XcdBarrier b; b.bar = bar; b.x = xb_xcc_id(); b.st = st;
+    if (threadIdx.x == 0) (void)xb_add(&bar[XB_XCNT(b.x)], 1u);
+    return b;
+}
+__device__ __forceinline__ void xcd_barrier_complete(unsigned* bar, unsigned x, unsigned& nloc, unsigned& nx) {
+    const unsigned G = gridDim.x * gridDim.y * gridDim.z;
+    unsigned sum, cnt, mine, sp = 0u;
+    for (;;) {
+        sum = 0u; cnt = 0u; mine = 0u;
+#pragma unroll
+        for (unsigned j = 0; j < 16; ++j) { const unsigned c = xb_ld(&bar[XB_XCNT(j)]); sum += c; cnt += (c > 0u) ? 1u : 0u; mine = (j == x) ? c : mine; }
+        if (sum == G) break;
+        __builtin_amdgcn_s_sleep(1);
+        if ((++sp & 255u) == 0u) { if (xb_ld(&bar[XB_TMO])) break; if (sp > XB_SPIN_CAP) { atomicAdd(&bar[XB_TMO], 1u); break; } }
+    }
+    nloc = mine > 0u ? mine : 1u; nx = cnt > 0u ? cnt : 1u;
+}
+
+__device__ __forceinline__ void xcd_barrier(const XcdBarrier& b) {
+    asm volatile("s_waitcnt vmcnt(0)" ::: "memory");
+    __syncthreads();
+    if (threadIdx.x == 0) {
+        unsigned* bar = b.bar;
+        __builtin_amdgcn_s_waitcnt(0);
+        unsigned nloc = b.st[0], nx = b.st[1];
+        if (nloc == 0u) { xcd_barrier_complete(bar, b.x, nloc, nx); b.st[0] = nloc; b.st[1] = nx; }
+        const unsigned old = xb_add(&bar[XB_XSUB(b.x)], 1u);
+        const unsigned gen = old / nloc;
+        if (old + 1u == (gen + 1u) * nloc) {
+            __builtin_amdgcn_fence(__ATOMIC_RELEASE, "agent");
+            asm volatile("s_waitcnt vmcnt(0)" ::: "memory");
+            const unsigned og = xb_add(&bar[XB_TOP], 1u);
+            const unsigned tg = og / nx;
+            if (og + 1u == (tg + 1u) * nx) xb_add(&bar[XB_TOPGEN], 1u);
+            else XB_SPIN(xb_ld(&bar[XB_TOPGEN]) == tg, bar);
+            __builtin_amdgcn_fence(__ATOMIC_ACQUIRE, "agent");
+            xb_add(&bar[XB_XGEN(b.x)], 1u);
+            asm volatile("s_waitcnt vmcnt(0)" ::: "memory");
+        } else {
+            XB_SPIN(xb_ld(&bar[XB_XGEN(b.x)]) == gen, bar);
+            __builtin_amdgcn_fence(__ATOMIC_ACQUIRE, "agent");
+            asm volatile("s_waitcnt vmcnt(0)" ::: "memory");
+        }
+    }
+    __syncthreads();
+}
+
 struct LayerP {
     const float *conv_w, *conv_b, *wga, *bga, *wgx, *bgx, *lam, *state_h, *state_conv;
-    const bf16 *XR, *YG; bf16* LRUO;
+    const bf16 *XR, *YG; bf16* LRUO; const bf16 *KB, *VB; float *kout, *vout;
     float *h_p, *conv_p, *h_s, *conv_s;
 };
 
@@ -643,11 +735,14 @@
     }
     const int vr = tid >> 3, c8 = (tid & 7) * 8;
     const bf16* xrp = P.XR + (size_t)R0 * 512 + ch0 + c8; const bf16* ygp = P.YG + (size_t)R0 * 512 + ch0 + c8; bf16* lop = P.LRUO + (size_t)R0 * 512 + ch0 + c8;
-    v4u xq, xq2, yq;
+    v4u xq, xq2, yq, kq, vq;
+    const bf16* kbp = P.KB + (size_t)R0 * 512 + ch0 + c8; const bf16* vbp = P.VB + (size_t)R0 * 512 + ch0 + c8;
+    float* kop = P.kout + (size_t)R0 * 512 + ch0 + c8; float* vop = P.vout + (size_t)R0 * 512 + ch0 + c8;
 #define LRU_LOADX(T0) do { const int tau = (T0) + vr - 3; const v4u z_ = {0u, 0u, 0u, 0u}; \
         xq = (tau >= 0 && tau < Tn) ? *(const v4u*)(xrp + (size_t)tau * 512) : z_; \
         xq2 = (tid < 24 && tau + 64 < Tn) ? *(const v4u*)(xrp + (size_t)(tau + 64) * 512) : z_; \
-        yq = ((T0) + vr < Tn) ? *(const v4u*)(ygp + (size_t)((T0) + vr) * 512) : z_; } while (0)
+        yq = ((T0) + vr < Tn) ? *(const v4u*)(ygp + (size_t)((T0) + vr) * 512) : z_; \
+        if (!samp) { kq = *(const v4u*)(kbp + (size_t)((T0) + vr) * 512); vq = *(const v4u*)(vbp + (size_t)((T0) + vr) * 512); } else { kq = z_; vq = z_; } } while (0)
     LRU_LOADX(0);
     for (int t0 = 0; t0 < Tn; t0 += 64) {
         const int nvalid = (Tn - t0) < 64 ? (Tn - t0) : 64;
@@ -658,6 +753,13 @@
               hi_[0] = bf2f(xq2[2] & 0xffffu); hi_[1] = bf2f(xq2[2] >> 16); hi_[2] = bf2f(xq2[3] & 0xffffu); hi_[3] = bf2f(xq2[3] >> 16);
               *(LAS f32x4*)(xrS + (64 + vr) * 64 + c8) = lo_; *(LAS f32x4*)(xrS + (64 + vr) * 64 + c8 + 4) = hi_; }
           *(LAS v4u*)(ygS + vr * 64 + c8) = yq; }
+        if (!samp) {
+            f32x4 a0, a1, b0, b1;
+            a0[0] = bf2f(kq[0] & 0xffffu); a0[1] = bf2f(kq[0] >> 16); a0[2] = bf2f(kq[1] & 0xffffu); a0[3] = bf2f(kq[1] >> 16); a1[0] = bf2f(kq[2] & 0xffffu); a1[1] = bf2f(kq[2] >> 16); a1[2] = bf2f(kq[3] & 0xffffu); a1[3] = bf2f(kq[3] >> 16);
+            b0[0] = bf2f(vq[0] & 0xffffu); b0[1] = bf2f(vq[0] >> 16); b0[2] = bf2f(vq[1] & 0xffffu); b0[3] = bf2f(vq[1] >> 16); b1[0] = bf2f(vq[2] & 0xffffu); b1[1] = bf2f(vq[2] >> 16); b1[2] = bf2f(vq[3] & 0xffffu); b1[3] = bf2f(vq[3] >> 16);
+            float* ko_ = kop + (size_t)(t0 + vr) * 512; float* vo_ = vop + (size_t)(t0 + vr) * 512;
+            *(f32x4*)ko_ = a0; *(f32x4*)(ko_ + 4) = a1; *(f32x4*)vo_ = b0; *(f32x4*)(vo_ + 4) = b1;
+        }
         if (samp && t0 == 0) { __syncthreads(); if (tid < 192) xrS[tid] = P.state_conv[(size_t)(b * 3 + w) * 512 + ch0 + lane]; }
         __syncthreads();
         if (t0 + 64 < Tn) LRU_LOADX(t0 + 64);
@@ -827,11 +929,19 @@
     const ArgsK ap = (ArgsK)__builtin_amdgcn_kernarg_segment_ptr();
     const int G = gridDim.x, bid = blockIdx.x;
     const int lo = ap->ph_lo, hi = ap->ph_hi;
+    volatile LAS unsigned* xst = (volatile LAS unsigned*)(lds + 131072 + 64);
+    if (threadIdx.x == 0) { xst[0] = 0u; xst[1] = 0u; }
+    __syncthreads();
+    XcdBarrier bar; bar.bar = (unsigned*)(ap->ws + WS_BAR); bar.x = 0; bar.st = xst;
 #define IN(k) (lo <= (k) && (k) < hi)
-#define SEAM(k) do { if (IN(k) && IN((k) + 1)) grid.sync(); } while (0)
-
-    if (PK(0) && IN(0)) {
+#define SEAM(k) do { if (IN(k) && IN((k) + 1)) xcd_barrier(bar); } while (0)
+
+#ifndef PROBE_P0N
+#define PROBE_P0N 1
+#endif
+    if (PK(0) && IN(0)) for (int rep_ = 0; rep_ < PROBE_P0N; ++rep_) {
         PH_BEGIN();
+        if (bid == 0) for (int i_ = tid; i_ < XCD_BAR_WORDS; i_ += 512) ((unsigned*)(ws + WS_BAR))[i_] = 0u;
         LAS float* scr = (LAS float*)(lds + wave * 16384);
         constexpr int I_IN = 16 * 88, I_OUT = 16 * 32, I_UP = 16 * 128, I_DN = 64 * 32, I_L = I_IN + I_OUT + I_UP + I_DN;
         for (int it = gw; it < 2 * I_L; it += NGW) {
@@ -858,7 +968,7 @@
                 if (lane == 0) { ssb[m] = s; ssb[M_ + m] = 0.f; ssb[2 * M_ + m] = 0.f; ssb[3 * M_ + m] = 0.f; } }
         }
     }
-    SEAM(0);
+    if (IN(0) && IN(1)) { grid.sync(); bar = xcd_barrier_post((unsigned*)(ap->ws + WS_BAR), xst); xcd_barrier(bar); }
 #ifdef PROBE_SYNC
     for (int i_ = 0; i_ < 8; ++i_) grid.sync();
 #endif
@@ -868,9 +978,22 @@
         const int pb = 1 + 7 * l;
         if (PK(1) && IN(pb)) {
             PH_BEGIN(); LAYER_PTRS();
-            pg8::Gemm g{XB, win_t, M_, NIN_, 1024}; pg8::StaticOrder S; S.init(M_, NIN_, G, bid);
+            if (l == 1) {
+                for (int m = MP_ + gw; m < M_; m += NGW) { const float* xr = out + (size_t)m * 1024; f32x4 v[4]; float s = 0.f;
+#pragma unroll
+                    for (int j = 0; j < 4; ++j) { v[j] = *(const f32x4*)(xr + 256 * j + 4 * lane); s += (v[j][0] * v[j][0] + v[j][1] * v[j][1]) + (v[j][2] * v[j][2] + v[j][3] * v[j][3]); }
+                    s = wave_sum(s);
+#pragma unroll
+                    for (int j = 0; j < 4; ++j) { v2u o; o.x = pk2(v[j][0], v[j][1]); o.y = pk2(v[j][2], v[j][3]); *(v2u*)(XB + (size_t)m * 1024 + 256 * j + 4 * lane) = o; }
+                    if (lane == 0) ssb[M_ + m] = s; }
+                xcd_barrier(bar);
+            }
+            pg8::Gemm g{XB, win_t, M_, NIN_, 1024, 1024}; pg8::StaticOrder S; S.init(M_, NIN_, G, bid);
             pg8::EpiIn E{QO, out, SLOT / 2, l, ssb + (size_t)l * M_, A->in[10] + l * 64, A->in[11] + l * 64, A->in[9] + l * 8};
             pg8::gemm_phase<pg8::EpiIn, pg8::StaticOrder, true, true, true>(lds, g, S, E);
+#ifdef PROBE_IN2
+            pg8::gemm_phase<pg8::EpiIn, pg8::StaticOrder, true, true, true>(lds, g, S, E);
+#endif
         }
         SEAM(pb);
 
@@ -880,7 +1003,7 @@
             P.conv_w = A->in[12] + l * 2048; P.conv_b = A->in[13] + l * 512; P.wga = A->in[14] + (size_t)l * 32768; P.bga = A->in[15] + l * 512;
             P.wgx = A->in[16] + (size_t)l * 32768; P.bgx = A->in[17] + l * 512; P.lam = A->in[18] + l * 512;
             P.state_h = A->in[5] + (size_t)l * DB_ * 512; P.state_conv = A->in[6] + (size_t)l * DB_ * 3 * 512;
-            P.XR = XRB; P.YG = YGB; P.LRUO = LRUO;
+            P.XR = XRB; P.YG = YGB; P.LRUO = LRUO; P.KB = KB; P.VB = VB; P.kout = kp; P.vout = vp;
             P.h_p = out + O_HP + (size_t)l * NB_ * 512; P.conv_p = out + O_CP + (size_t)l * NB_ * 3 * 512; P.h_s = out + O_HS + (size_t)l * DB_ * 512; P.conv_s = out + O_CS + (size_t)l * DB_ * 3 * 512;
             for (int u = bid; u < 256; u += G) lru_unit(lds, tid, P, u >> 3, u & 7, false);
 #ifdef PROBE_LRU
@@ -906,6 +1029,9 @@
                     attn_body::attn_unit<64>(u >> 3, u & 7, qb, (const attn_body::bf16*)QO, (const attn_body::bf16*)KB, (const attn_body::bf16*)VB, (attn_body::bf16*)QO, cbp + (size_t)u * T_, (char*)lds_raw);
             }
             SampP SPp{QO, QO, A->in[2] + (size_t)l * DB_ * PAST_ * 512, A->in[3] + (size_t)l * DB_ * PAST_ * 512, A->in[4] + (size_t)l * DB_ * PAST_ * 8, ksm, vsm, lfs};
+#ifdef PROBE_SATTN
+            { SampP SPq = SPp; SPq.O = MIX; for (int u = bid; u < 256; u += G) sattn_unit(lds, tid, SPq, u >> 3, u & 7); }
+#endif
             if (PK(9)) for (int u = bid; u < 256; u += G) sattn_unit(lds, tid, SPp, u >> 3, u & 7);
         }
         SEAM(pb + 2);
@@ -935,7 +1061,7 @@
 
         if (PK(5) && IN(pb + 4)) {
             PH_BEGIN(); LAYER_PTRS();
-            pg8::Gemm g{MIX, wout_t, M_, 1024, 1024}; pg8::StaticOrder S; S.init(M_, 1024, G, bid);
+            pg8::Gemm g{MIX, wout_t, M_, 1024, 1024, 1024}; pg8::StaticOrder S; S.init(M_, 1024, G, bid);
             pg8::EpiRes E{l == 0 ? A->in[0] : out, l == 0 ? A->in[1] : out + (size_t)MP_ * 1024, out, XB, ssb + (size_t)(2 + l) * M_, 1};
             pg8::gemm_phase<pg8::EpiRes, pg8::StaticOrder, true, true, false>(lds, g, S, E);
         }
@@ -943,7 +1069,7 @@
 
         if (PK(6) && IN(pb + 5)) {
             PH_BEGIN(); LAYER_PTRS();
-            pg8::Gemm g{XB, wup_t, M_, FF_, 1024}; pg8::StaticOrder S; S.init(M_, FF_, G, bid);
+            pg8::Gemm g{XB, wup_t, M_, FF_, 1024, 1024}; pg8::StaticOrder S; S.init(M_, FF_, G, bid);
             pg8::EpiUp E{HB, ssb + (size_t)(2 + l) * M_};
             pg8::gemm_phase<pg8::EpiUp, pg8::StaticOrder, true, true, false>(lds, g, S, E);
 #ifdef PROBE_UP2
@@ -954,9 +1080,12 @@
 
         if (PK(7) && IN(pb + 6)) {
             PH_BEGIN(); LAYER_PTRS();
-            pg8::Gemm g{HB, wdn_t, M_, 1024, FF_}; pg8::StaticOrder S; S.init(M_, 1024, G, bid);
+            pg8::Gemm g{HB, wdn_t, MP_, 1024, FF_, FF_}; pg8::StaticOrder S; S.init(MP_, 1024, G, bid);
             pg8::EpiRes E{out, out + (size_t)MP_ * 1024, out, XB, ssb + (size_t)M_, l == 0 ? 1 : 0};
             pg8::gemm_phase<pg8::EpiRes, pg8::StaticOrder, true, true, false>(lds, g, S, E);
+            pg8::Gemm g2{HB, wdn_t, M_, 1024, 1024, FF_}; pg8::SampSplitOrder S2{bid};
+            pg8::EpiAtomic E2{out};
+            pg8::gemm_phase<pg8::EpiAtomic, pg8::SampSplitOrder, true, true, false>(lds, g2, S2, E2);
         }
         SEAM(pb + 6);
     }
```
